# Performance work log

Hardware: AMD Instinct MI355X
Metric: run time of the kernel (lower is better)

The kernel has to match this reference:

```python
"""One inference step of a hybrid Griffin/Hawk-style decoder trunk (DEPTH layers) for two request groups that share the same weights.

Per layer (pre-norm, plain residual):
  h = x + W_o( sigmoid(g_lru) * (LRU_branch @ W_lru_out) + sigmoid(g_attn) * (ATTN_branch @ W_attn_out) )
  out = h + (relu(rmsnorm(h) @ W_up))^2 @ W_down
where rmsnorm(x) @ W_in is ONE combined projection whose columns are split into
[lru x-branch | lru gelu gate | q | k | v | merge gate lru | merge gate attn].
  LRU branch : width-4 causal depthwise conv -> RG-LRU (block-diagonal gates, scan over positions) -> * gelu(gate)
  ATTN branch: sliding-window (WINDOW past keys + self) GQA with ALiBi and learned per-head sinks,
               computed in banded 128-query blocks; the 16 meta tokens are global keys (always visible, no ALiBi penalty).
A final RMSNorm follows the stack. 16 learned meta tokens are prepended to prompt sequences (dropped from y_prompt).

Inputs:
  x_prompt (BATCH, SEQ, D_MODEL); x_sample (DEC_BATCH, DEC_SEQ, D_MODEL)
  cache_meta_k / cache_meta_v (DEPTH, DEC_BATCH, N_META, N_KV_HEADS, HEAD_DIM)
  cache_win_k / cache_win_v   (DEPTH, DEC_BATCH, CW, N_KV_HEADS, HEAD_DIM), CW = min(WINDOW, PAST_LEN),
                              rows at positions PAST_LEN-CW .. PAST_LEN-1
  state_conv (DEPTH, DEC_BATCH, CONV_W-1, LRU_WIDTH); state_h (DEPTH, DEC_BATCH, LRU_WIDTH)
  weights (leading DEPTH axis except meta_tokens (N_META, D_MODEL) and final_norm_g (D_MODEL,)).
Returns tuple:
  y_prompt (BATCH, SEQ, D_MODEL), y_sample (DEC_BATCH, DEC_SEQ, D_MODEL),
  meta_k_prompt, meta_v_prompt (DEPTH, BATCH, N_META, N_KV_HEADS, HEAD_DIM),
  win_k_prompt, win_v_prompt   (DEPTH, BATCH, CW, N_KV_HEADS, HEAD_DIM),
  conv_prompt (DEPTH, BATCH, CONV_W-1, LRU_WIDTH), h_prompt (DEPTH, BATCH, LRU_WIDTH),
  win_k_sample, win_v_sample   (DEPTH, DEC_BATCH, CW, N_KV_HEADS, HEAD_DIM),
  conv_sample (DEPTH, DEC_BATCH, CONV_W-1, LRU_WIDTH), h_sample (DEPTH, DEC_BATCH, LRU_WIDTH)
"""
import functools
import jax, jax.numpy as jnp
from jax import lax

D_MODEL = 2048
BATCH = 1
SEQ = 16384
DEPTH = 1
DEC_BATCH = 128
DEC_SEQ = 1
PAST_LEN = 16384

N_META = 16
LRU_WIDTH = 1024
N_LRU_BLOCKS = 8
LRU_BLOCK = LRU_WIDTH // N_LRU_BLOCKS
CONV_W = 4
LRU_C = 8.0
N_HEADS = 16
N_KV_HEADS = 4
HEAD_DIM = 64
GROUP = N_HEADS // N_KV_HEADS
ATTN_WIDTH = N_HEADS * HEAD_DIM
KV_WIDTH = N_KV_HEADS * HEAD_DIM
WINDOW = 128
BLOCK = 128
D_FF = 4 * D_MODEL
EPS = 1e-6
NEG_INF = -1e30
SPLIT_IDX = (LRU_WIDTH, 2 * LRU_WIDTH, 2 * LRU_WIDTH + ATTN_WIDTH, 2 * LRU_WIDTH + ATTN_WIDTH + KV_WIDTH, 2 * LRU_WIDTH + ATTN_WIDTH + 2 * KV_WIDTH, 2 * LRU_WIDTH + ATTN_WIDTH + 2 * KV_WIDTH + D_MODEL)
IN_WIDTH = SPLIT_IDX[-1] + D_MODEL


def rms_norm(x, g):
    xf = x.astype(jnp.float32)
    y = xf * lax.rsqrt(jnp.mean(xf * xf, axis=-1, keepdims=True) + EPS) * g.astype(jnp.float32)
    return y.astype(x.dtype)


def alibi_slopes():
    return 2.0 ** (-8.0 * jnp.arange(1, N_HEADS + 1, dtype=jnp.float32) / N_HEADS)


def sink_attention(q, k, v, dist, valid, sinks):
    qf = q.astype(jnp.float32) * (HEAD_DIM ** -0.5)
    s = jnp.einsum('...qhgd,...khd->...hgqk', qf, k.astype(jnp.float32))
    slopes = alibi_slopes().reshape(N_KV_HEADS, GROUP, 1, 1)
    s = jnp.where(valid, s - slopes * dist, NEG_INF)
    sink = sinks.astype(jnp.float32).reshape(N_KV_HEADS, GROUP, 1, 1)
    m = jnp.maximum(jnp.max(s, axis=-1, keepdims=True), sink)
    e = jnp.exp(s - m)
    p = e / (jnp.sum(e, axis=-1, keepdims=True) + jnp.exp(sink - m))
    o = jnp.einsum('...hgqk,...khd->...qhgd', p, v.astype(jnp.float32))
    return o.astype(q.dtype)


def prompt_attention(q, k, v, sinks, cache_len):
    B, T = q.shape[0], q.shape[1]
    pad = (-T) % BLOCK
    Tp = T + pad
    nb = Tp // BLOCK
    qb = jnp.pad(q, ((0, 0), (pad, 0), (0, 0), (0, 0), (0, 0))).reshape(B, nb, BLOCK, N_KV_HEADS, GROUP, HEAD_DIM)

    def band(a):
        ext = jnp.pad(a, ((0, 0), (pad + BLOCK, 0), (0, 0), (0, 0)))
        prev = ext[:, :Tp].reshape(B, nb, BLOCK, N_KV_HEADS, HEAD_DIM)
        cur = ext[:, BLOCK:].reshape(B, nb, BLOCK, N_KV_HEADS, HEAD_DIM)
        meta = jnp.broadcast_to(a[:, None, :N_META], (B, nb, N_META, N_KV_HEADS, HEAD_DIM))
        return jnp.concatenate([meta, prev, cur], axis=2)

    kb, vb = band(k), band(v)
    r = jnp.arange(BLOCK)[:, None]
    c = jnp.arange(2 * BLOCK)[None, :]
    blk = jnp.arange(nb)[:, None, None]
    q_pos = blk * BLOCK + r[None] - pad
    k_pos = (blk - 1) * BLOCK + c[None] - pad
    d = q_pos - k_pos
    band_valid = (d >= 0) & (d <= WINDOW) & (k_pos >= N_META)
    meta_valid = q_pos >= jnp.arange(N_META)
    valid = jnp.concatenate([meta_valid, band_valid], axis=-1)[:, None, None]
    dist = jnp.concatenate([jnp.zeros((BLOCK, N_META), jnp.int32), r + BLOCK - c], axis=-1).astype(jnp.float32)
    o = sink_attention(qb, kb, vb, dist, valid, sinks)
    o = o.reshape(B, Tp, ATTN_WIDTH)[:, pad:]
    return o, (k[:, :N_META], v[:, :N_META], k[:, T - cache_len:], v[:, T - cache_len:])


def sample_attention(q, k, v, meta_k, meta_v, win_k, win_v, sinks):
    B, S = q.shape[0], q.shape[1]
    Lb = win_k.shape[1]
    kw = jnp.concatenate([win_k.astype(k.dtype), k], axis=1)
    vw = jnp.concatenate([win_v.astype(v.dtype), v], axis=1)
    kc = jnp.concatenate([meta_k.astype(k.dtype), kw], axis=1)
    vc = jnp.concatenate([meta_v.astype(v.dtype), vw], axis=1)
    i = jnp.arange(S)[:, None]
    j = jnp.arange(Lb + S)[None, :]
    d = i + Lb - j
    k_pos = PAST_LEN - Lb + j
    band_valid = (d >= 0) & (d <= WINDOW) & (k_pos >= N_META)
    valid = jnp.concatenate([jnp.ones((S, N_META), bool), band_valid], axis=-1)
    dist = jnp.concatenate([jnp.zeros((S, N_META), jnp.int32), d], axis=-1).astype(jnp.float32)
    o = sink_attention(q, kc, vc, dist, valid, sinks).reshape(B, S, ATTN_WIDTH)
    return o, (kw[:, -Lb:], vw[:, -Lb:])


def causal_conv(x_ext, w, b):
    L = x_ext.shape[1] - (CONV_W - 1)
    y = x_ext[:, 0:L] * w[0]
    for t in range(1, CONV_W):
        y = y + x_ext[:, t:t + L] * w[t]
    return y + b


def block_diag(x, w, b):
    B, L = x.shape[0], x.shape[1]
    y = jnp.einsum('blni,nij->blnj', x.reshape(B, L, N_LRU_BLOCKS, LRU_BLOCK), w)
    return y.reshape(B, L, LRU_WIDTH) + b


def rg_lru(xc, h0, w_gx, b_gx, w_ga, b_ga, a_param):
    gate_x = jax.nn.sigmoid(block_diag(xc, w_gx, b_gx)).astype(jnp.float32)
    gate_a = jax.nn.sigmoid(block_diag(xc, w_ga, b_ga)).astype(jnp.float32)
    log_a = -LRU_C * gate_a * jax.nn.softplus(-a_param.astype(jnp.float32))
    a = jnp.exp(log_a)
    b = jnp.sqrt(-jnp.expm1(2.0 * log_a)) * gate_x * xc.astype(jnp.float32)

    def step(h, ab):
        a_t, b_t = ab
        h = a_t * h + b_t
        return h, h

    h_last, hs = lax.scan(step, h0.astype(jnp.float32), (jnp.swapaxes(a, 0, 1), jnp.swapaxes(b, 0, 1)))
    return jnp.swapaxes(hs, 0, 1).astype(xc.dtype), h_last.astype(h0.dtype)


def trunk_layer(x, conv_prev, h0, attend, norm1_g, w_in, conv_w, conv_b, w_gate_x, b_gate_x, w_gate_a, b_gate_a,
                lru_a_param, w_lru_out, w_attn_out, w_o, norm2_g, w_mlp_up, w_mlp_down):
    B, L = x.shape[0], x.shape[1]
    xn = rms_norm(x, norm1_g)
    proj = xn @ w_in
    xb, yb, q, k, v, g_lru, g_attn = jnp.split(proj, SPLIT_IDX, axis=-1)
    x_ext = jnp.concatenate([conv_prev.astype(xb.dtype), xb], axis=1)
    xc = causal_conv(x_ext, conv_w, conv_b)
    hs, h_last = rg_lru(xc, h0, w_gate_x, b_gate_x, w_gate_a, b_gate_a, lru_a_param)
    lru_out = jax.nn.gelu(yb) * hs
    q = q.reshape(B, L, N_KV_HEADS, GROUP, HEAD_DIM)
    k = k.reshape(B, L, N_KV_HEADS, HEAD_DIM)
    v = v.reshape(B, L, N_KV_HEADS, HEAD_DIM)
    attn_out, attn_state = attend(q, k, v)
    merged = jax.nn.sigmoid(g_lru) * (lru_out @ w_lru_out) + jax.nn.sigmoid(g_attn) * (attn_out @ w_attn_out)
    h = x + merged @ w_o
    u = jnp.square(jax.nn.relu(rms_norm(h, norm2_g) @ w_mlp_up))
    out = h + u @ w_mlp_down
    return out, x_ext[:, -(CONV_W - 1):], h_last, attn_state


def setup_inputs(seed: int = 0) -> dict:
    key = jax.random.key(seed)
    ks = jax.random.split(key, 32)
    cw = min(WINDOW, PAST_LEN)

    def nrm(k, shape, scale):
        return jax.random.normal(k, shape, jnp.float32) * scale

    u = jax.random.uniform(ks[14], (DEPTH, LRU_WIDTH), jnp.float32, 0.9, 0.999)
    s = u ** (1.0 / LRU_C)
    lru_a_param = jnp.log(s) - jnp.log1p(-s)
    return {
        "x_prompt": nrm(ks[0], (BATCH, SEQ, D_MODEL), 1.0),
        "x_sample": nrm(ks[1], (DEC_BATCH, DEC_SEQ, D_MODEL), 1.0),
        "cache_meta_k": nrm(ks[2], (DEPTH, DEC_BATCH, N_META, N_KV_HEADS, HEAD_DIM), 1.0),
        "cache_meta_v": nrm(ks[3], (DEPTH, DEC_BATCH, N_META, N_KV_HEADS, HEAD_DIM), 1.0),
        "cache_win_k": nrm(ks[4], (DEPTH, DEC_BATCH, cw, N_KV_HEADS, HEAD_DIM), 1.0),
        "cache_win_v": nrm(ks[5], (DEPTH, DEC_BATCH, cw, N_KV_HEADS, HEAD_DIM), 1.0),
        "state_conv": nrm(ks[6], (DEPTH, DEC_BATCH, CONV_W - 1, LRU_WIDTH), 1.0),
        "state_h": nrm(ks[7], (DEPTH, DEC_BATCH, LRU_WIDTH), 0.5),
        "meta_tokens": nrm(ks[8], (N_META, D_MODEL), 1.0),
        "norm1_g": 1.0 + nrm(ks[9], (DEPTH, D_MODEL), 0.02),
        "w_in": nrm(ks[10], (DEPTH, D_MODEL, IN_WIDTH), D_MODEL ** -0.5),
        "conv_w": nrm(ks[11], (DEPTH, CONV_W, LRU_WIDTH), CONV_W ** -0.5),
        "conv_b": nrm(ks[12], (DEPTH, LRU_WIDTH), 0.02),
        "w_gate_x": nrm(ks[13], (DEPTH, N_LRU_BLOCKS, LRU_BLOCK, LRU_BLOCK), LRU_BLOCK ** -0.5),
        "b_gate_x": nrm(ks[15], (DEPTH, LRU_WIDTH), 0.02),
        "w_gate_a": nrm(ks[16], (DEPTH, N_LRU_BLOCKS, LRU_BLOCK, LRU_BLOCK), LRU_BLOCK ** -0.5),
        "b_gate_a": nrm(ks[17], (DEPTH, LRU_WIDTH), 0.02),
        "lru_a_param": lru_a_param,
        "attn_sinks": nrm(ks[18], (DEPTH, N_HEADS), 0.5),
        "w_lru_out": nrm(ks[19], (DEPTH, LRU_WIDTH, D_MODEL), LRU_WIDTH ** -0.5),
        "w_attn_out": nrm(ks[20], (DEPTH, ATTN_WIDTH, D_MODEL), ATTN_WIDTH ** -0.5),
        "w_o": nrm(ks[21], (DEPTH, D_MODEL, D_MODEL), D_MODEL ** -0.5),
        "norm2_g": 1.0 + nrm(ks[22], (DEPTH, D_MODEL), 0.02),
        "w_mlp_up": nrm(ks[23], (DEPTH, D_MODEL, D_FF), D_MODEL ** -0.5),
        "w_mlp_down": nrm(ks[24], (DEPTH, D_FF, D_MODEL), D_FF ** -0.5),
        "final_norm_g": 1.0 + nrm(ks[25], (D_MODEL,), 0.02),
    }


def reference(x_prompt, x_sample, cache_meta_k, cache_meta_v, cache_win_k, cache_win_v, state_conv, state_h,
              meta_tokens, norm1_g, w_in, conv_w, conv_b, w_gate_x, b_gate_x, w_gate_a, b_gate_a, lru_a_param,
              attn_sinks, w_lru_out, w_attn_out, w_o, norm2_g, w_mlp_up, w_mlp_down, final_norm_g):
    B = x_prompt.shape[0]
    cw = min(WINDOW, PAST_LEN)
    xp = jnp.concatenate([jnp.broadcast_to(meta_tokens.astype(x_prompt.dtype)[None], (B, N_META, D_MODEL)), x_prompt], axis=1)
    xs = x_sample
    p_mk, p_mv, p_wk, p_wv, p_conv, p_h = [], [], [], [], [], []
    s_wk, s_wv, s_conv, s_h = [], [], [], []
    for l in range(DEPTH):
        lp = (norm1_g[l], w_in[l], conv_w[l], conv_b[l], w_gate_x[l], b_gate_x[l], w_gate_a[l], b_gate_a[l],
              lru_a_param[l], w_lru_out[l], w_attn_out[l], w_o[l], norm2_g[l], w_mlp_up[l], w_mlp_down[l])
        attend_p = functools.partial(prompt_attention, sinks=attn_sinks[l], cache_len=cw)
        conv0 = jnp.zeros((B, CONV_W - 1, LRU_WIDTH), xp.dtype)
        h0 = jnp.zeros((B, LRU_WIDTH), state_h.dtype)
        xp, conv_p, h_p, (mk, mv, wk, wv) = trunk_layer(xp, conv0, h0, attend_p, *lp)
        p_mk.append(mk)
        p_mv.append(mv)
        p_wk.append(wk)
        p_wv.append(wv)
        p_conv.append(conv_p)
        p_h.append(h_p)
        attend_s = functools.partial(sample_attention, meta_k=cache_meta_k[l], meta_v=cache_meta_v[l],
                                     win_k=cache_win_k[l], win_v=cache_win_v[l], sinks=attn_sinks[l])
        xs, conv_s, h_s, (wk_s, wv_s) = trunk_layer(xs, state_conv[l], state_h[l], attend_s, *lp)
        s_wk.append(wk_s)
        s_wv.append(wv_s)
        s_conv.append(conv_s)
        s_h.append(h_s)
    y_prompt = rms_norm(xp, final_norm_g)[:, N_META:]
    y_sample = rms_norm(xs, final_norm_g)
    return (y_prompt, y_sample, jnp.stack(p_mk), jnp.stack(p_mv), jnp.stack(p_wk), jnp.stack(p_wv), jnp.stack(p_conv), jnp.stack(p_h), jnp.stack(s_wk), jnp.stack(s_wv), jnp.stack(s_conv), jnp.stack(s_h))
```

## Files before the change

### kernel.hip

```cpp
#include <hip/hip_runtime.h>
#include <hip/hip_cooperative_groups.h>
#include <cstdio>
#include <cstdint>
namespace cg = cooperative_groups;

#ifndef MK_N_LAUNCHES
#define MK_N_LAUNCHES 1
#endif
constexpr int N_PHASES = 9;

namespace pg8 {
#define PG8_LAS __attribute__((address_space(3)))
typedef unsigned short bf16_t;
typedef short bf16x8 __attribute__((ext_vector_type(8)));
typedef float f32x4 __attribute__((ext_vector_type(4)));
typedef unsigned u32x4 __attribute__((ext_vector_type(4)));
constexpr int BM = 256, BK = 64, HALF = 128, HTB = HALF * BK * 2, STAGE_BYTES = 8 * HTB, NXCD = 8, WGM = 8;

__host__ __device__ __forceinline__ int lds_byte(int r, int c) { const int st = (r >> 4) * 2 + (c >> 5), rr = r & 15, cc = c & 31, ob = rr * 64 + cc * 2; return st * 1024 + (ob ^ (((ob >> 9) & 1) << 5)); }
__host__ __device__ __forceinline__ void stage_rc(int b, int& R, int& C) { const int st = b / 1024, sb = b % 1024, swz = sb ^ (((sb >> 9) & 1) << 5); R = (st >> 1) * 16 + swz / 64; C = (st & 1) * 32 + (swz % 64) / 2; }
__host__ __device__ __forceinline__ int perm32(int rho) { const int n = rho >> 4, i = rho & 15; return 8 * (i >> 2) + 4 * n + (i & 3); }

struct Unit { int pm, pn, kind; };
struct Gemm { const bf16_t* A; const bf16_t* Bt; int M, N, K; };

struct StaticOrder {
    int nM, nN, nwg, G, c;
    __host__ __device__ void init(int M, int N, int G_, int c_) { nM = M / BM; nN = N / BM; nwg = nM * nN; G = G_; c = c_; }
    __host__ __device__ bool next(int i, Unit& u) const {
        const long L = (long)i * G + c; if (L >= nwg) return false;
        int wgid = (int)L; { const int q = nwg / NXCD, r = nwg % NXCD, xcd = wgid % NXCD, off = wgid / NXCD; wgid = (xcd < r ? xcd * (q + 1) : r * (q + 1) + (xcd - r) * q) + off; }
        const int nig = WGM * nN, gid = wgid / nig, fm = gid * WGM, gsz = (nM - fm) < WGM ? (nM - fm) : WGM;
        u.pm = fm + ((wgid % nig) % gsz); u.pn = (wgid % nig) / gsz; u.kind = 0; return true;
    }
    __device__ __forceinline__ const char* a_tile(const Gemm& g, const Unit& u, size_t tstep) const { return (const char*)g.A + (size_t)u.pm * tstep; }
    __device__ __forceinline__ const char* b_tile(const Gemm& g, const Unit& u, size_t tstep) const { return (const char*)g.Bt + (size_t)u.pn * tstep; }
    __device__ __forceinline__ void a_ready(const Unit&) const {}
    __device__ __forceinline__ void done(const Unit&) const {}
};
struct ProjOrder : StaticOrder {
    int n1, vtile;
    __host__ __device__ bool next(int i, Unit& u) const {
        const long L = (long)i * G + c; if (L < nwg) return StaticOrder::next(i, u);
        if (L >= nwg + n1) return false;
        u.pm = 0; u.pn = (int)(L - nwg); u.kind = 1; return true;
    }
    __device__ __forceinline__ const char* a_tile(const Gemm& g, const Unit& u, size_t tstep) const { return u.kind ? (const char*)g.Bt + (size_t)vtile * tstep : (const char*)g.A + (size_t)u.pm * tstep; }
    __device__ __forceinline__ const char* b_tile(const Gemm& g, const Unit& u, size_t tstep) const { return u.kind ? (const char*)g.A + (size_t)u.pn * tstep : (const char*)g.Bt + (size_t)u.pn * tstep; }
};

typedef float f32x2_t __attribute__((ext_vector_type(2))); typedef __bf16 bf16x2_t __attribute__((ext_vector_type(2)));
__device__ __forceinline__ unsigned cvt_pk_bf16(float lo, float hi) { f32x2_t v = {lo, hi}; bf16x2_t b = __builtin_convertvector(v, bf16x2_t); return __builtin_bit_cast(unsigned, b); }
__device__ __forceinline__ float bf_lo(unsigned w) { return __uint_as_float(w << 16); }
__device__ __forceinline__ float bf_hi(unsigned w) { return __uint_as_float(w & 0xffff0000u); }
__device__ __forceinline__ float sigmoidf_(float x) { return __builtin_amdgcn_rcpf(1.0f + __builtin_amdgcn_exp2f(-1.4426950408889634f * x)); }

struct EpiProj {
    static constexpr bool PERM = true;
    bf16_t* O0; int ldc0; bf16_t* O1; int ldc1;
    __device__ __forceinline__ void operator()(const f32x4 (&acc)[2][2][4][2], const Unit& u, int wr, int wc, int fr, int fq) const {
        bf16_t* O = u.kind ? O1 : O0; const int ldc = u.kind ? ldc1 : ldc0;
        const int row0 = u.pm * BM + wr * 64 + fr; const int col0 = u.pn * BM + wc * 32 + 8 * fq;
#pragma unroll
        for (int ai = 0; ai < 2; ++ai)
#pragma unroll
            for (int m = 0; m < 4; ++m) { bf16_t* rowp = O + (size_t)(row0 + ai * HALF + m * 16) * ldc + col0;
#pragma unroll
                for (int bj = 0; bj < 2; ++bj) { const f32x4 v0 = acc[ai][bj][m][0], v1 = acc[ai][bj][m][1];
                    u32x4 w; w.x = cvt_pk_bf16(v0[0], v0[1]); w.y = cvt_pk_bf16(v0[2], v0[3]); w.z = cvt_pk_bf16(v1[0], v1[1]); w.w = cvt_pk_bf16(v1[2], v1[3]);
                    *(u32x4*)(rowp + bj * HALF) = w; } }
    }
};
struct BigBuf { float* main; float* tail;
    __device__ __forceinline__ float* tile(int pm) const { return pm < 64 ? main + (size_t)pm * 256 * 2048 : tail; } };
struct BigBufC { const float* main; const float* tail;
    __device__ __forceinline__ const float* tile(int pm) const { return pm < 64 ? main + (size_t)pm * 256 * 2048 : tail; } };

struct EpiGateF32 {
    static constexpr bool PERM = true;
    BigBuf T; const bf16_t* gate; int gld;
    __device__ __forceinline__ void operator()(const f32x4 (&acc)[2][2][4][2], const Unit& u, int wr, int wc, int fr, int fq) const {
        const int rl0 = wr * 64 + fr; const int col0 = u.pn * BM + wc * 32 + 8 * fq; float* tb = T.tile(u.pm);
#pragma unroll
        for (int ai = 0; ai < 2; ++ai)
#pragma unroll
            for (int m = 0; m < 4; ++m) { const int rl = rl0 + ai * HALF + m * 16; const bf16_t* gp = gate + (size_t)(u.pm * BM + rl) * gld + col0; float* tp = tb + (size_t)rl * 2048 + col0;
#pragma unroll
                for (int bj = 0; bj < 2; ++bj) { const u32x4 g = *(const u32x4*)(gp + bj * HALF); const f32x4 v0 = acc[ai][bj][m][0], v1 = acc[ai][bj][m][1];
                    f32x4 o0, o1;
                    o0[0] = sigmoidf_(bf_lo(g.x)) * v0[0]; o0[1] = sigmoidf_(bf_hi(g.x)) * v0[1]; o0[2] = sigmoidf_(bf_lo(g.y)) * v0[2]; o0[3] = sigmoidf_(bf_hi(g.y)) * v0[3];
                    o1[0] = sigmoidf_(bf_lo(g.z)) * v1[0]; o1[1] = sigmoidf_(bf_hi(g.z)) * v1[1]; o1[2] = sigmoidf_(bf_lo(g.w)) * v1[2]; o1[3] = sigmoidf_(bf_hi(g.w)) * v1[3];
                    *(f32x4*)(tp + bj * HALF) = o0; *(f32x4*)(tp + bj * HALF + 4) = o1; }
                if (m & 1) asm volatile("" ::: "memory"); }
    }
};
struct EpiMerge {
    static constexpr bool PERM = true;
    BigBufC T; const bf16_t* gate; int gld; bf16_t* O;
    __device__ __forceinline__ void operator()(const f32x4 (&acc)[2][2][4][2], const Unit& u, int wr, int wc, int fr, int fq) const {
        const int rl0 = wr * 64 + fr; const int col0 = u.pn * BM + wc * 32 + 8 * fq; const float* tb = T.tile(u.pm);
#pragma unroll
        for (int ai = 0; ai < 2; ++ai)
#pragma unroll
            for (int m = 0; m < 4; ++m) { const int rl = rl0 + ai * HALF + m * 16; const size_t grow = (size_t)(u.pm * BM + rl);
                const bf16_t* gp = gate + grow * gld + col0; const float* tp = tb + (size_t)rl * 2048 + col0; bf16_t* op = O + grow * 2048 + col0;
#pragma unroll
                for (int bj = 0; bj < 2; ++bj) { const u32x4 g = *(const u32x4*)(gp + bj * HALF); const f32x4 t0 = *(const f32x4*)(tp + bj * HALF), t1 = *(const f32x4*)(tp + bj * HALF + 4);
                    const f32x4 v0 = acc[ai][bj][m][0], v1 = acc[ai][bj][m][1];
                    f32x4 o0, o1;
                    o0[0] = sigmoidf_(bf_lo(g.x)) * v0[0] + t0[0]; o0[1] = sigmoidf_(bf_hi(g.x)) * v0[1] + t0[1]; o0[2] = sigmoidf_(bf_lo(g.y)) * v0[2] + t0[2]; o0[3] = sigmoidf_(bf_hi(g.y)) * v0[3] + t0[3];
                    o1[0] = sigmoidf_(bf_lo(g.z)) * v1[0] + t1[0]; o1[1] = sigmoidf_(bf_hi(g.z)) * v1[1] + t1[1]; o1[2] = sigmoidf_(bf_lo(g.w)) * v1[2] + t1[2]; o1[3] = sigmoidf_(bf_hi(g.w)) * v1[3] + t1[3];
                    u32x4 w; w.x = cvt_pk_bf16(o0[0], o0[1]); w.y = cvt_pk_bf16(o0[2], o0[3]); w.z = cvt_pk_bf16(o1[0], o1[1]); w.w = cvt_pk_bf16(o1[2], o1[3]);
                    *(u32x4*)(op + bj * HALF) = w; }
                if (m & 1) asm volatile("" ::: "memory"); }
    }
};
struct EpiResid {
    static constexpr bool PERM = true;
    BigBufC X; BigBuf Hh; bf16_t* HB; float* ss;
    __device__ __forceinline__ void operator()(const f32x4 (&acc)[2][2][4][2], const Unit& u, int wr, int wc, int fr, int fq) const {
        const int rl0 = wr * 64 + fr; const int col0 = u.pn * BM + wc * 32 + 8 * fq; const float* xb = X.tile(u.pm); float* hb_ = Hh.tile(u.pm);
#pragma unroll
        for (int ai = 0; ai < 2; ++ai)
#pragma unroll
            for (int m = 0; m < 4; ++m) { const int rl = rl0 + ai * HALF + m * 16; const size_t grow = (size_t)(u.pm * BM + rl);
                const float* xp = xb + (size_t)rl * 2048 + col0; float* hp = hb_ + (size_t)rl * 2048 + col0; bf16_t* op = HB + grow * 2048 + col0; float q = 0.f;
#pragma unroll
                for (int bj = 0; bj < 2; ++bj) { const f32x4 x0 = *(const f32x4*)(xp + bj * HALF), x1 = *(const f32x4*)(xp + bj * HALF + 4);
                    const f32x4 o0 = acc[ai][bj][m][0] + x0, o1 = acc[ai][bj][m][1] + x1;
                    q += (o0[0] * o0[0] + o0[1] * o0[1]) + (o0[2] * o0[2] + o0[3] * o0[3]) + (o1[0] * o1[0] + o1[1] * o1[1]) + (o1[2] * o1[2] + o1[3] * o1[3]);
                    *(f32x4*)(hp + bj * HALF) = o0; *(f32x4*)(hp + bj * HALF + 4) = o1;
                    u32x4 w; w.x = cvt_pk_bf16(o0[0], o0[1]); w.y = cvt_pk_bf16(o0[2], o0[3]); w.z = cvt_pk_bf16(o1[0], o1[1]); w.w = cvt_pk_bf16(o1[2], o1[3]);
                    *(u32x4*)(op + bj * HALF) = w; }
                q += __shfl_xor(q, 16); q += __shfl_xor(q, 32);
                if (fq == 0) atomicAdd(ss + grow, q);
                if (m & 1) asm volatile("" ::: "memory"); }
    }
};
struct EpiUp {
    static constexpr bool PERM = true;
    const float* ss; bf16_t* O;
    __device__ __forceinline__ void operator()(const f32x4 (&acc)[2][2][4][2], const Unit& u, int wr, int wc, int fr, int fq) const {
        const int row0 = u.pm * BM + wr * 64 + fr; const int col0 = u.pn * BM + wc * 32 + 8 * fq;
        float rs[2][4];
#pragma unroll
        for (int ai = 0; ai < 2; ++ai)
#pragma unroll
            for (int m = 0; m < 4; ++m) rs[ai][m] = __builtin_amdgcn_rsqf(ss[row0 + ai * HALF + m * 16] * (1.0f / 2048.0f) + 1e-6f);
#pragma unroll
        for (int ai = 0; ai < 2; ++ai)
#pragma unroll
            for (int m = 0; m < 4; ++m) { bf16_t* rowp = O + (size_t)(row0 + ai * HALF + m * 16) * 8192 + col0; const float r = rs[ai][m];
#pragma unroll
                for (int bj = 0; bj < 2; ++bj) { f32x4 v0 = acc[ai][bj][m][0] * r, v1 = acc[ai][bj][m][1] * r;
#pragma unroll
                    for (int j = 0; j < 4; ++j) { const float a = fmaxf(v0[j], 0.f), b = fmaxf(v1[j], 0.f); v0[j] = a * a; v1[j] = b * b; }
                    u32x4 w; w.x = cvt_pk_bf16(v0[0], v0[1]); w.y = cvt_pk_bf16(v0[2], v0[3]); w.z = cvt_pk_bf16(v1[0], v1[1]); w.w = cvt_pk_bf16(v1[2], v1[3]);
                    *(u32x4*)(rowp + bj * HALF) = w; } }
    }
};
struct EpiDown {
    static constexpr bool PERM = true;
    BigBuf Hh;
    __device__ __forceinline__ void operator()(const f32x4 (&acc)[2][2][4][2], const Unit& u, int wr, int wc, int fr, int fq) const {
        const int rl0 = wr * 64 + fr; const int col0 = u.pn * BM + wc * 32 + 8 * fq; float* hb_ = Hh.tile(u.pm);
#pragma unroll
        for (int ai = 0; ai < 2; ++ai)
#pragma unroll
            for (int m = 0; m < 4; ++m) { const int rl = rl0 + ai * HALF + m * 16; float* hp = hb_ + (size_t)rl * 2048 + col0;
#pragma unroll
                for (int bj = 0; bj < 2; ++bj) { const f32x4 x0 = *(const f32x4*)(hp + bj * HALF), x1 = *(const f32x4*)(hp + bj * HALF + 4);
                    *(f32x4*)(hp + bj * HALF) = acc[ai][bj][m][0] + x0; *(f32x4*)(hp + bj * HALF + 4) = acc[ai][bj][m][1] + x1; }
                if (m & 1) asm volatile("" ::: "memory"); }
    }
};

template <class Epi, class Sched, bool ALIGN_EPI = false, bool SP2 = false>
__device__ __forceinline__ void gemm_phase(PG8_LAS unsigned char* lds, const Gemm g, const Sched& S, const Epi& E) {
    const int tid = threadIdx.x, wid = __builtin_amdgcn_readfirstlane(tid >> 6), lane = tid & 63, wr = wid >> 2, wc = wid & 3, fr = lane & 15, fq = lane >> 4;
    const int K = g.K, nt = K / BK;
    unsigned voffA[2], voffB[2];
#pragma unroll
    for (int i = 0; i < 2; ++i) { int R, C; stage_rc(tid * 16 + i * 8192, R, C); const int Rb = Epi::PERM ? ((R & ~31) + perm32(R & 31)) : R;
        voffA[i] = (unsigned)(R * K + C) * 2u; voffB[i] = (unsigned)(Rb * K + C) * 2u; }
    const size_t kstep = (size_t)(BK * 2);
    const size_t hstep = (size_t)HALF * K * 2;
    const size_t tstep = 2 * hstep;
    const unsigned ldsw = (unsigned)wid * 1024u;
    const int aoff = lds_byte(wr * 64 + fr, fq * 8), boff = lds_byte(wc * 32 + fr, fq * 8);
#define PG8_SA(b, h) (((b) * 2 + (h)) * HTB)
#define PG8_SB(b, h) ((4 + (b) * 2 + (h)) * HTB)
#define PG8_STAGE(bufoff, gbase, voff) do { _Pragma("unroll") for (int _i = 0; _i < 2; ++_i) \
        __builtin_amdgcn_global_load_lds((const unsigned*)((const char*)(gbase) + (voff)[_i]), (PG8_LAS unsigned*)(lds + (bufoff) + ldsw + _i * 8192), 16, 0, 0); } while (0)
#define PG8_LDA(dst, b, h) do { _Pragma("unroll") for (int m = 0; m < 4; ++m) _Pragma("unroll") for (int k = 0; k < 2; ++k) dst[m][k] = *(const PG8_LAS bf16x8*)(lds + PG8_SA(b, h) + aoff + m * 2048 + k * 1024); } while (0)
#define PG8_LDB(dst, b, h) do { _Pragma("unroll") for (int n = 0; n < 2; ++n) _Pragma("unroll") for (int k = 0; k < 2; ++k) dst[n][k] = *(const PG8_LAS bf16x8*)(lds + PG8_SB(b, h) + boff + n * 2048 + k * 1024); } while (0)
#define PG8_MMA(ai, bj, At, Bt) do { __builtin_amdgcn_s_setprio(1); _Pragma("unroll") for (int m = 0; m < 4; ++m) _Pragma("unroll") for (int n = 0; n < 2; ++n) _Pragma("unroll") for (int k = 0; k < 2; ++k) \
        acc[ai][bj][m][n] = __builtin_amdgcn_mfma_f32_16x16x32_bf16(Bt[n][k], At[m][k], acc[ai][bj][m][n], 0, 0, 0); __builtin_amdgcn_s_setprio(0); } while (0)
#define PG8_WAIT_V(n) asm volatile("s_waitcnt vmcnt(" #n ")" ::: "memory")
#define PG8_WAIT_L(n) asm volatile("s_waitcnt lgkmcnt(" #n ")" ::: "memory")
#define PG8_BAR __builtin_amdgcn_s_barrier()
#define PG8_SCHED __builtin_amdgcn_sched_barrier(0)
    Unit cur, nxt; int ui = 0;
    if (!S.next(0, cur)) return;
    f32x4 acc[2][2][4][2];
#pragma unroll
    for (int a = 0; a < 2; ++a)
#pragma unroll
        for (int b = 0; b < 2; ++b)
#pragma unroll
            for (int m = 0; m < 4; ++m)
#pragma unroll
                for (int n = 0; n < 2; ++n) acc[a][b][m][n] = (f32x4){0.f, 0.f, 0.f, 0.f};
    bf16x8 At[4][2], B0[2][2], B1[2][2];
    const char* cA = S.a_tile(g, cur, tstep); const char* cB = S.b_tile(g, cur, tstep);
    S.a_ready(cur);
    if constexpr (SP2) {
        PG8_STAGE(PG8_SB(0, 0), cB, voffB); PG8_STAGE(PG8_SB(0, 1), cB + hstep, voffB); PG8_STAGE(PG8_SA(0, 0), cA, voffA); PG8_STAGE(PG8_SA(0, 1), cA + hstep, voffA);
        if (wr == 1) PG8_BAR;
        PG8_WAIT_V(2); PG8_BAR;
        PG8_STAGE(PG8_SB(1, 0), cB + kstep, voffB); PG8_STAGE(PG8_SA(1, 0), cA + kstep, voffA); PG8_STAGE(PG8_SB(1, 1), cB + hstep + kstep, voffB);
        PG8_WAIT_V(6); PG8_BAR;
    } else {
        PG8_STAGE(PG8_SB(0, 0), cB, voffB); PG8_STAGE(PG8_SA(0, 0), cA, voffA); PG8_STAGE(PG8_SB(0, 1), cB + hstep, voffB); PG8_STAGE(PG8_SA(0, 1), cA + hstep, voffA);
        if (wr == 1) PG8_BAR;
        PG8_WAIT_V(4); PG8_BAR;
        PG8_STAGE(PG8_SB(1, 0), cB + kstep, voffB); PG8_STAGE(PG8_SA(1, 0), cA + kstep, voffA); PG8_STAGE(PG8_SB(1, 1), cB + hstep + kstep, voffB);
        PG8_WAIT_V(6); PG8_BAR;
    }
    for (;;) {
        const bool has_next = S.next(ui + 1, nxt);
        const char* nA = has_next ? S.a_tile(g, nxt, tstep) : cA; const char* nB = has_next ? S.b_tile(g, nxt, tstep) : cB;
        for (int t = 0; t < nt; t += 2) {
            const bool last = (t == nt - 2);
            const char* a1 = cA + (size_t)(t + 1) * kstep;
            const char* a2 = last ? nA : cA + (size_t)(t + 2) * kstep; const char* b2 = last ? nB : cB + (size_t)(t + 2) * kstep;
            const char* a3 = a2 + kstep; const char* b3 = b2 + kstep;
            if (last && has_next) S.a_ready(nxt);
            if constexpr (SP2) {
            PG8_LDB(B0, 0, 0); PG8_LDB(B1, 0, 1); PG8_SCHED; PG8_LDA(At, 0, 0); PG8_STAGE(PG8_SA(1, 1), a1 + hstep, voffA);
            PG8_WAIT_V(8); PG8_WAIT_L(0); PG8_BAR; PG8_MMA(0, 0, At, B0); PG8_MMA(0, 1, At, B1); PG8_BAR; PG8_SCHED;
            PG8_LDA(At, 0, 1); PG8_STAGE(PG8_SB(0, 0), b2, voffB); PG8_STAGE(PG8_SB(0, 1), b2 + hstep, voffB); PG8_STAGE(PG8_SA(0, 0), a2, voffA);
            PG8_WAIT_V(8); PG8_WAIT_L(0); PG8_BAR; PG8_MMA(1, 0, At, B0); PG8_MMA(1, 1, At, B1); PG8_BAR; PG8_SCHED;
            PG8_LDB(B0, 1, 0); PG8_LDB(B1, 1, 1); PG8_SCHED; PG8_LDA(At, 1, 0); PG8_STAGE(PG8_SA(0, 1), a2 + hstep, voffA);
            PG8_WAIT_V(8); PG8_WAIT_L(0); PG8_BAR; PG8_MMA(0, 0, At, B0); PG8_MMA(0, 1, At, B1); PG8_BAR; PG8_SCHED;
            PG8_LDA(At, 1, 1); PG8_STAGE(PG8_SB(1, 0), b3, voffB); PG8_STAGE(PG8_SB(1, 1), b3 + hstep, voffB); PG8_STAGE(PG8_SA(1, 0), a3, voffA);
            PG8_WAIT_V(8); PG8_WAIT_L(0); PG8_BAR; PG8_MMA(1, 0, At, B0); PG8_MMA(1, 1, At, B1); PG8_BAR; PG8_SCHED;
            } else {
            PG8_LDB(B0, 0, 0); PG8_SCHED; PG8_LDA(At, 0, 0); PG8_STAGE(PG8_SA(1, 1), a1 + hstep, voffA);
            PG8_WAIT_L(8); PG8_BAR; PG8_WAIT_L(0); PG8_MMA(0, 0, At, B0); PG8_BAR; PG8_SCHED;
            PG8_LDB(B1, 0, 1); PG8_STAGE(PG8_SB(0, 0), b2, voffB);
            PG8_BAR; PG8_WAIT_L(0); PG8_MMA(0, 1, At, B1); PG8_BAR;
            PG8_LDA(At, 0, 1); PG8_STAGE(PG8_SA(0, 0), a2, voffA);
            PG8_BAR; PG8_WAIT_L(0); PG8_MMA(1, 0, At, B0); PG8_BAR; PG8_SCHED;
            PG8_STAGE(PG8_SB(0, 1), b2 + hstep, voffB);
            PG8_WAIT_V(6); PG8_BAR; PG8_MMA(1, 1, At, B1); PG8_BAR;
            PG8_LDB(B0, 1, 0); PG8_SCHED; PG8_LDA(At, 1, 0); PG8_STAGE(PG8_SA(0, 1), a2 + hstep, voffA);
            PG8_WAIT_L(8); PG8_BAR; PG8_WAIT_L(0); PG8_MMA(0, 0, At, B0); PG8_BAR; PG8_SCHED;
            PG8_LDB(B1, 1, 1); PG8_STAGE(PG8_SB(1, 0), b3, voffB);
            PG8_BAR; PG8_WAIT_L(0); PG8_MMA(0, 1, At, B1); PG8_BAR;
            PG8_LDA(At, 1, 1); PG8_STAGE(PG8_SA(1, 0), a3, voffA);
            PG8_BAR; PG8_WAIT_L(0); PG8_MMA(1, 0, At, B0); PG8_BAR; PG8_SCHED;
            PG8_STAGE(PG8_SB(1, 1), b3 + hstep, voffB);
            PG8_WAIT_V(6); PG8_BAR; PG8_MMA(1, 1, At, B1); PG8_BAR;
            }
        }
        if constexpr (ALIGN_EPI) { if (wr == 0) PG8_BAR; }
        E(acc, cur, wr, wc, fr, fq); S.done(cur);
        if (!has_next) break;
#pragma unroll
        for (int a = 0; a < 2; ++a)
#pragma unroll
            for (int b = 0; b < 2; ++b)
#pragma unroll
                for (int m = 0; m < 4; ++m)
#pragma unroll
                    for (int n = 0; n < 2; ++n) acc[a][b][m][n] = (f32x4){0.f, 0.f, 0.f, 0.f};
        cur = nxt; cA = nA; cB = nB; ++ui;
        if constexpr (ALIGN_EPI) { if (wr == 1) PG8_BAR; }
    }
    PG8_WAIT_V(0);
    if constexpr (!ALIGN_EPI) { if (wr == 0) PG8_BAR; }
    PG8_BAR;
#undef PG8_SA
#undef PG8_SB
#undef PG8_STAGE
#undef PG8_LDA
#undef PG8_LDB
#undef PG8_MMA
#undef PG8_WAIT_V
#undef PG8_WAIT_L
#undef PG8_BAR
#undef PG8_SCHED
}
}

typedef unsigned short bf16;
typedef float f32x4 __attribute__((ext_vector_type(4)));
typedef float f32x16 __attribute__((ext_vector_type(16)));
typedef short bf16x8 __attribute__((ext_vector_type(8)));
typedef unsigned u32x4 __attribute__((ext_vector_type(4)));
typedef unsigned u32x2 __attribute__((ext_vector_type(2)));
#define LAS __attribute__((address_space(3)))
#define DI __device__ __forceinline__

constexpr int DM = 2048, TX = 16384, NMETA = 16, NSAMP = 128, MROWS = 16640;
constexpr int ROW_SAMP = 16384, ROW_META = 16512, ROW_PAD = 16528;
constexpr int LRUW = 1024, INW = 7680, DFF = 8192, NWAVES = 8;
constexpr int C_XB = 0, C_YB = 1024, C_Q = 2048, C_K = 3072, C_V = 3328, C_GL = 3584, C_GA = 5632;
constexpr float RMS_EPS = 1e-6f, LOG2E = 1.4426950408889634f;
constexpr size_t O_Y = 0, O_YS = 33554432, O_MK = 33816576, O_MV = 33820672, O_WK = 33824768, O_WV = 33857536, O_CONV = 33890304, O_H = 33893376,
                 O_WKS = 33894400, O_WVS = 38088704, O_CONVS = 42283008, O_HS = 42676224, O_END = 42807296;
constexpr size_t MiB = 1u << 20;
constexpr size_t WS_WO = 1 * MiB, WS_WUP = 9 * MiB, WS_WDN = 41 * MiB, WS_WLRU = 73 * MiB, WS_WATT = 77 * MiB, WS_WG = 81 * MiB;
constexpr size_t WS_PROJ = 82 * MiB;
constexpr size_t WS_U = 82 * MiB;
constexpr size_t WS_B = 342 * MiB;
constexpr size_t WS_LRUO = WS_B, WS_ATTO = WS_B + (size_t)MROWS * 1024 * 2;
constexpr size_t WS_C = 407 * MiB;
constexpr size_t WS_WIN = WS_C, WS_VT = WS_C + 30 * MiB;
constexpr size_t WS_TAILF = 472 * MiB, WS_XTAIL = 474 * MiB, WS_AGG = 476 * MiB, WS_SS = 479 * MiB, WS_END = 480 * MiB;
constexpr int NCHUNK_SEQ = 257;
constexpr int LDS_BYTES = 147456;

struct Args { const float* in[26]; float* out; unsigned char* ws; int ph_lo, ph_hi; };

DI float bf2f(bf16 x) { return __uint_as_float((unsigned)x << 16); }
DI float bflo(unsigned w) { return __uint_as_float(w << 16); }
DI float bfhi(unsigned w) { return __uint_as_float(w & 0xffff0000u); }
DI unsigned pk2(float lo, float hi) { return pg8::cvt_pk_bf16(lo, hi); }
DI float wave_sum(float v) {
#pragma unroll
    for (int o = 1; o < 64; o <<= 1) v += __shfl_xor(v, o);
    return v;
}
DI float wave_max(float v) {
#pragma unroll
    for (int o = 1; o < 64; o <<= 1) v = fmaxf(v, __shfl_xor(v, o));
    return v;
}
DI float sigm(float x) { return __builtin_amdgcn_rcpf(1.0f + __builtin_amdgcn_exp2f(-LOG2E * x)); }
DI float gelu_tanh(float x) {
    const float y = 0.7978845608028654f * (x + 0.044715f * x * x * x);
    return x * sigm(2.0f * y);
}
DI float neg_expm1(float x) {
    if (x > -0.125f) { float p = 1.0f / 720.0f; p = p * x + 1.0f / 120.0f; p = p * x + 1.0f / 24.0f; p = p * x + 1.0f / 6.0f; p = p * x + 0.5f; p = p * x + 1.0f; return -(p * x); }
    return 1.0f - __builtin_amdgcn_exp2f(LOG2E * x);
}

DI void p0_transpose_item(const float* W, int K, int N, bf16* WT, int row_off, const float* kscale, LAS float* scr, int item, int lane) {
    const int nblk = N / 32, kb = item / nblk, nb = item % nblk, k0 = 64 * kb, n0 = 32 * nb;
#pragma unroll 8
    for (int i = 0; i < 32; ++i) { const int kk = 2 * i + (lane >> 5); float v = W[(size_t)(k0 + kk) * N + n0 + (lane & 31)]; if (kscale) v *= kscale[k0 + kk]; scr[kk * 33 + (lane & 31)] = v; }
    asm volatile("s_waitcnt lgkmcnt(0)" ::: "memory");
    const int c = lane & 7;
#pragma unroll
    for (int j = 0; j < 4; ++j) { const int n = (lane >> 3) + 8 * j; const LAS float* s = scr + (8 * c) * 33 + n;
        u32x4 o; o.x = pk2(s[0 * 33], s[1 * 33]); o.y = pk2(s[2 * 33], s[3 * 33]); o.z = pk2(s[4 * 33], s[5 * 33]); o.w = pk2(s[6 * 33], s[7 * 33]);
        *(u32x4*)(WT + (size_t)(row_off + n0 + n) * K + k0 + 8 * c) = o; }
    asm volatile("s_waitcnt lgkmcnt(0)" ::: "memory");
}
DI void p0_norm_row(const float* xrow, const float* g, bf16* orow, float* xcopy, int lane) {
    f32x4 v[8]; float s = 0.f;
#pragma unroll
    for (int j = 0; j < 8; ++j) { v[j] = xrow ? *((const f32x4*)xrow + lane + 64 * j) : (f32x4){0.f, 0.f, 0.f, 0.f}; s += (v[j].x * v[j].x + v[j].y * v[j].y) + (v[j].z * v[j].z + v[j].w * v[j].w); }
    if (xcopy) {
#pragma unroll
        for (int j = 0; j < 8; ++j) *((f32x4*)xcopy + lane + 64 * j) = v[j]; }
    const float r = __builtin_amdgcn_rsqf(wave_sum(s) * (1.0f / DM) + RMS_EPS);
#pragma unroll
    for (int j = 0; j < 8; ++j) { const f32x4 gg = *((const f32x4*)g + lane + 64 * j); const f32x4 o = v[j] * r * gg;
        u32x2 w; w.x = pk2(o.x, o.y); w.y = pk2(o.z, o.w); *((u32x2*)orow + lane + 64 * j) = w; }
}

DI int crow(int r, int hi) { return (r & 3) + 8 * (r >> 2) + 4 * hi; }
constexpr int KS_STRIDE = 144, VT_STRIDE = 584, ATT_KS = 0, ATT_VT = 288 * KS_STRIDE  , ATT_LDS = ATT_VT + 64 * VT_STRIDE;
DI void attn_unit(LAS unsigned char* lds, const bf16* proj, const bf16* Vt, bf16* atto, const float* sinks, int qb, int g) {
    const int tid = threadIdx.x, lane = tid & 63, r32 = lane & 31, hi = lane >> 5; const int wave = __builtin_amdgcn_readfirstlane(tid >> 6);
    const int tok0 = 128 * (qb - 1);
    for (int i = tid; i < 288 * 8; i += 512) {
        const int kk = i >> 3, ch = i & 7; u32x4 v = (u32x4){0u, 0u, 0u, 0u};
        if (kk < 272) { int row = (kk < 256) ? tok0 + kk : ROW_META + (kk - 256); if (row < 0) row = 0;
            v = *(const u32x4*)(proj + (size_t)row * INW + C_K + g * 64 + ch * 8); }
        *(LAS u32x4*)(lds + ATT_KS + kk * KS_STRIDE + ch * 16) = v;
    }
    for (int i = tid; i < 64 * 36; i += 512) {
        const int d = i / 36, kc = i - d * 36; u32x4 v = (u32x4){0u, 0u, 0u, 0u};
        if (kc < 34) { const int row = (kc < 32) ? tok0 + 8 * kc : ROW_META + 8 * (kc - 32);
            if (row >= 0) v = *(const u32x4*)(Vt + (size_t)(g * 64 + d) * MROWS + row); }
        LAS u32x2* dst = (LAS u32x2*)(lds + ATT_VT + d * VT_STRIDE + kc * 16);
        dst[0] = (u32x2){v.x, v.y}; dst[1] = (u32x2){v.z, v.w};
    }
    __syncthreads();
    constexpr float C1 = 0.125f * LOG2E;
#pragma unroll 1
    for (int tsk = wave; tsk < 16; tsk += 8) {
        const int hh = tsk & 3, sl = tsk >> 2, h = 4 * g + hh;
        const float sl2 = __builtin_amdgcn_exp2f(-0.5f * (float)(h + 1)) * LOG2E;
        const float sink2 = sinks[h] * LOG2E;
        const int tok = 128 * qb + 32 * sl + r32;
        bf16x8 qf[4];
#pragma unroll
        for (int ks = 0; ks < 4; ++ks) qf[ks] = *(const bf16x8*)(proj + (size_t)tok * INW + C_Q + h * 64 + 16 * ks + 8 * hi);
        f32x16 S[6];
#pragma unroll
        for (int t = 0; t < 6; ++t) {
            const int base = (t < 5) ? 32 * (sl + t) : 256;
            f32x16 a = {};
#pragma unroll
            for (int ks = 0; ks < 4; ++ks) { const bf16x8 kf = *(const LAS bf16x8*)(lds + ATT_KS + (base + r32) * KS_STRIDE + (16 * ks + 8 * hi) * 2);
                a = __builtin_amdgcn_mfma_f32_32x32x16_bf16(kf, qf[ks], a, 0, 0, 0); }
            S[t] = a; __builtin_amdgcn_sched_barrier(0);
        }
        int rb = r32 - 4 * hi; asm volatile("" : "+v"(rb));
        const float negb = -sl2 * (float)rb;
        float mx = sink2;
#pragma unroll
        for (int t = 0; t < 6; ++t) {
            const bool tile_dead = (t < 5) && (qb == 0) && (sl + t < 4);
#pragma unroll
            for (int r = 0; r < 16; ++r) {
                const int cc = (r & 3) + 8 * (r >> 2);
                float v; bool ok;
                if (t < 5) { v = fmaf(S[t][r], C1, fmaf(-sl2, (float)(128 - 32 * t - cc), negb));
                             ok = !tile_dead && (t != 0 || rb <= cc) && (t != 4 || cc <= rb); }
                else { v = S[t][r] * C1; ok = (r < 8); }
                v = ok ? v : -1e30f; S[t][r] = v; mx = fmaxf(mx, v);
            }
        }
        mx = fmaxf(mx, __shfl_xor(mx, 32));
        float sum = 0.f;
#pragma unroll
        for (int t = 0; t < 6; ++t)
#pragma unroll
            for (int r = 0; r < 16; ++r) { const float e = __builtin_amdgcn_exp2f(S[t][r] - mx); S[t][r] = e; sum += e; }
        sum += __shfl_xor(sum, 32);
        const float inv = 1.0f / (sum + __builtin_amdgcn_exp2f(sink2 - mx));
        f32x16 O[2]; O[0] = (f32x16){}; O[1] = (f32x16){};
#pragma unroll
        for (int t = 0; t < 6; ++t) {
            const int base = (t < 5) ? 32 * (sl + t) : 256;
#pragma unroll
            for (int ks = 0; ks < 2; ++ks) {
                u32x4 pw; pw.x = pk2(S[t][8 * ks + 0] * inv, S[t][8 * ks + 1] * inv); pw.y = pk2(S[t][8 * ks + 2] * inv, S[t][8 * ks + 3] * inv);
                pw.z = pk2(S[t][8 * ks + 4] * inv, S[t][8 * ks + 5] * inv); pw.w = pk2(S[t][8 * ks + 6] * inv, S[t][8 * ks + 7] * inv);
                const bf16x8 pb = __builtin_bit_cast(bf16x8, pw);
#pragma unroll
                for (int dt = 0; dt < 2; ++dt) {
                    const LAS unsigned char* vp = lds + ATT_VT + (r32 + 32 * dt) * VT_STRIDE + (base + 16 * ks + 4 * hi) * 2;
                    const u32x2 v0 = *(const LAS u32x2*)vp, v1 = *(const LAS u32x2*)(vp + 16);
                    const u32x4 vw = (u32x4){v0.x, v0.y, v1.x, v1.y};
                    O[dt] = __builtin_amdgcn_mfma_f32_32x32x16_bf16(__builtin_bit_cast(bf16x8, vw), pb, O[dt], 0, 0, 0);
                }
                __builtin_amdgcn_sched_barrier(0);
            }
        }
        bf16* op = atto + (size_t)tok * 1024 + h * 64;
#pragma unroll
        for (int dt = 0; dt < 2; ++dt)
#pragma unroll
            for (int gq = 0; gq < 4; ++gq) { u32x2 w; w.x = pk2(O[dt][4 * gq + 0], O[dt][4 * gq + 1]); w.y = pk2(O[dt][4 * gq + 2], O[dt][4 * gq + 3]);
                *(u32x2*)(op + 32 * dt + 8 * gq + 4 * hi) = w; }
    }
    __syncthreads();
}

constexpr int SA_LDS_PER_WAVE = 4096;
DI void sample_attn_task(LAS unsigned char* wlds, const bf16* proj, const float* cmk, const float* cmv, const float* cwk, const float* cwv, const float* sinks,
                         bf16* atto, float* out_wk, float* out_wv, int b, int g, int lane) {
    LAS float* qs = (LAS float*)wlds; LAS float* sc = (LAS float*)(wlds + 1024);
    const size_t row = (size_t)(ROW_SAMP + b);
#pragma unroll
    for (int hh = 0; hh < 4; ++hh) qs[hh * 64 + lane] = bf2f(proj[row * INW + C_Q + (4 * g + hh) * 64 + lane]);
    asm volatile("s_waitcnt lgkmcnt(0)" ::: "memory");
#pragma unroll 1
    for (int rr = 0; rr < 3; ++rr) {
        const int j = lane + 64 * rr;
        float s0 = 0.f, s1 = 0.f, s2 = 0.f, s3 = 0.f;
        if (j < 145) {
            if (j < 144) {
                const float* kp = (j < 16) ? cmk + ((size_t)(b * 16 + j) * 4 + g) * 64 : cwk + ((size_t)(b * 128 + (j - 16)) * 4 + g) * 64;
                float* okp = (j >= 17) ? out_wk + ((size_t)(b * 128 + (j - 17)) * 4 + g) * 64 : nullptr;
#pragma unroll 4
                for (int d4 = 0; d4 < 16; ++d4) { const f32x4 kv = *((const f32x4*)kp + d4);
                    if (okp) *((f32x4*)okp + d4) = kv;
                    const f32x4 q0 = *(const LAS f32x4*)(qs + 0 * 64 + 4 * d4), q1 = *(const LAS f32x4*)(qs + 1 * 64 + 4 * d4), q2 = *(const LAS f32x4*)(qs + 2 * 64 + 4 * d4), q3 = *(const LAS f32x4*)(qs + 3 * 64 + 4 * d4);
                    s0 += q0.x * kv.x + q0.y * kv.y + q0.z * kv.z + q0.w * kv.w; s1 += q1.x * kv.x + q1.y * kv.y + q1.z * kv.z + q1.w * kv.w;
                    s2 += q2.x * kv.x + q2.y * kv.y + q2.z * kv.z + q2.w * kv.w; s3 += q3.x * kv.x + q3.y * kv.y + q3.z * kv.z + q3.w * kv.w; }
            } else {
                const bf16* kp = proj + row * INW + C_K + g * 64; float* okp = out_wk + ((size_t)(b * 128 + 127) * 4 + g) * 64;
#pragma unroll 4
                for (int d4 = 0; d4 < 16; ++d4) { const u32x2 w = *((const u32x2*)kp + d4); const f32x4 kv = (f32x4){bflo(w.x), bfhi(w.x), bflo(w.y), bfhi(w.y)};
                    *((f32x4*)okp + d4) = kv;
                    const f32x4 q0 = *(const LAS f32x4*)(qs + 0 * 64 + 4 * d4), q1 = *(const LAS f32x4*)(qs + 1 * 64 + 4 * d4), q2 = *(const LAS f32x4*)(qs + 2 * 64 + 4 * d4), q3 = *(const LAS f32x4*)(qs + 3 * 64 + 4 * d4);
                    s0 += q0.x * kv.x + q0.y * kv.y + q0.z * kv.z + q0.w * kv.w; s1 += q1.x * kv.x + q1.y * kv.y + q1.z * kv.z + q1.w * kv.w;
                    s2 += q2.x * kv.x + q2.y * kv.y + q2.z * kv.z + q2.w * kv.w; s3 += q3.x * kv.x + q3.y * kv.y + q3.z * kv.z + q3.w * kv.w; }
            }
            const float dist = (j < 16) ? 0.f : (float)(144 - j);
            const float b0 = __builtin_amdgcn_exp2f(-0.5f * (float)(4 * g + 1)), b1 = __builtin_amdgcn_exp2f(-0.5f * (float)(4 * g + 2)), b2 = __builtin_amdgcn_exp2f(-0.5f * (float)(4 * g + 3)), b3 = __builtin_amdgcn_exp2f(-0.5f * (float)(4 * g + 4));
            sc[0 * 160 + j] = s0 * 0.125f - b0 * dist; sc[1 * 160 + j] = s1 * 0.125f - b1 * dist; sc[2 * 160 + j] = s2 * 0.125f - b2 * dist; sc[3 * 160 + j] = s3 * 0.125f - b3 * dist;
        }
    }
    asm volatile("s_waitcnt lgkmcnt(0)" ::: "memory");
#pragma unroll
    for (int hh = 0; hh < 4; ++hh) {
        const float sink = sinks[4 * g + hh];
        float v[3]; float mx = sink;
#pragma unroll
        for (int rr = 0; rr < 3; ++rr) { const int j = lane + 64 * rr; v[rr] = (j < 145) ? sc[hh * 160 + j] : -1e30f; mx = fmaxf(mx, v[rr]); }
        mx = wave_max(mx);
        float sum = 0.f;
#pragma unroll
        for (int rr = 0; rr < 3; ++rr) { v[rr] = __builtin_amdgcn_exp2f((v[rr] - mx) * LOG2E); sum += v[rr]; }
        sum = wave_sum(sum);
        const float inv = 1.0f / (sum + __builtin_amdgcn_exp2f((sink - mx) * LOG2E));
#pragma unroll
        for (int rr = 0; rr < 3; ++rr) { const int j = lane + 64 * rr; if (j < 145) sc[hh * 160 + j] = v[rr] * inv; }
    }
    asm volatile("s_waitcnt lgkmcnt(0)" ::: "memory");
    float o0 = 0.f, o1 = 0.f, o2 = 0.f, o3 = 0.f;
#pragma unroll 4
    for (int j = 0; j < 144; ++j) {
        const float* vp = (j < 16) ? cmv + ((size_t)(b * 16 + j) * 4 + g) * 64 : cwv + ((size_t)(b * 128 + (j - 16)) * 4 + g) * 64;
        const float vv = vp[lane];
        if (j >= 17) out_wv[((size_t)(b * 128 + (j - 17)) * 4 + g) * 64 + lane] = vv;
        o0 += sc[0 * 160 + j] * vv; o1 += sc[1 * 160 + j] * vv; o2 += sc[2 * 160 + j] * vv; o3 += sc[3 * 160 + j] * vv;
    }
    { const float vv = bf2f(proj[row * INW + C_V + g * 64 + lane]);
      out_wv[((size_t)(b * 128 + 127) * 4 + g) * 64 + lane] = vv;
      o0 += sc[0 * 160 + 144] * vv; o1 += sc[1 * 160 + 144] * vv; o2 += sc[2 * 160 + 144] * vv; o3 += sc[3 * 160 + 144] * vv; }
    bf16* op = atto + row * 1024 + (4 * g) * 64 + lane;
    op[0] = (bf16)(pk2(o0, 0.f) & 0xffffu); op[64] = (bf16)(pk2(o1, 0.f) & 0xffffu); op[128] = (bf16)(pk2(o2, 0.f) & 0xffffu); op[192] = (bf16)(pk2(o3, 0.f) & 0xffffu);
    asm volatile("s_waitcnt lgkmcnt(0)" ::: "memory");
}


constexpr int SK_KC = 512, SK_STRIDE = 1040, SK_BUF = 32 * SK_STRIDE;
template <class F> DI void skinny_task(LAS unsigned char* lds, const bf16* A, int lda, const bf16* Wt, int ldw, int n0, int k0, int klen, F epi) {
    const int tid = threadIdx.x, lane = tid & 63, l15 = lane & 15, kq = lane >> 4; const int wave = __builtin_amdgcn_readfirstlane(tid >> 6);
    typedef float f32x4v __attribute__((ext_vector_type(4)));
    const int wcol = tid >> 4, wpart = tid & 15;
    const bf16* wsrc = Wt + (size_t)(n0 + wcol) * ldw + k0 + wpart * 8;
    const bf16* asrc = A + (size_t)(16 * wave + l15) * lda + k0 + 8 * kq;
    const int nch = klen / SK_KC;
    u32x4 wreg[4];
#pragma unroll
    for (int i = 0; i < 4; ++i) wreg[i] = *(const u32x4*)(wsrc + i * 128);
#pragma unroll
    for (int i = 0; i < 4; ++i) *(LAS u32x4*)(lds + wcol * SK_STRIDE + (wpart + 16 * i) * 16) = wreg[i];
    __syncthreads();
    f32x4v acc0 = {0.f, 0.f, 0.f, 0.f}, acc1 = {0.f, 0.f, 0.f, 0.f};
#pragma unroll 1
    for (int c = 0; c < nch; ++c) {
        const bool more = (c + 1 < nch);
        if (more) {
#pragma unroll
            for (int i = 0; i < 4; ++i) wreg[i] = *(const u32x4*)(wsrc + (size_t)(c + 1) * SK_KC + i * 128); }
        bf16x8 af[16];
#pragma unroll
        for (int sI = 0; sI < 16; ++sI) af[sI] = *(const bf16x8*)(asrc + (size_t)c * SK_KC + 32 * sI);
        const LAS unsigned char* wb = lds + (c & 1) * SK_BUF;
#pragma unroll
        for (int sI = 0; sI < 16; ++sI) {
            const bf16x8 b0 = *(const LAS bf16x8*)(wb + l15 * SK_STRIDE + (32 * sI + 8 * kq) * 2);
            const bf16x8 b1 = *(const LAS bf16x8*)(wb + (16 + l15) * SK_STRIDE + (32 * sI + 8 * kq) * 2);
            acc0 = __builtin_amdgcn_mfma_f32_16x16x32_bf16(af[sI], b0, acc0, 0, 0, 0);
            acc1 = __builtin_amdgcn_mfma_f32_16x16x32_bf16(af[sI], b1, acc1, 0, 0, 0);
        }
        if (more) {
#pragma unroll
            for (int i = 0; i < 4; ++i) *(LAS u32x4*)(lds + ((c + 1) & 1) * SK_BUF + wcol * SK_STRIDE + (wpart + 16 * i) * 16) = wreg[i]; }
        __syncthreads();
    }
#pragma unroll
    for (int r = 0; r < 4; ++r) { const int row = 16 * wave + 4 * kq + r; epi(row, n0 + l15, acc0[r]); epi(row, n0 + 16 + l15, acc1[r]); }
}

constexpr int LRU_G = 0;
constexpr int LRU_XCF = 65536;
constexpr int LRU_XCB = 98304;
constexpr int LRU_CARRY = 115712;
constexpr int LRU_LDS = 119808;
struct LruP { const bf16* proj; const bf16* wg; const float* conv_w; const float* conv_b; const float* bgx; const float* bga; const float* aparam;
              const float* state_conv; const float* state_h; float* agg; bf16* lruo; float* out_hs; };
template <int MODE>
DI void lru_unit(LAS unsigned char* lds, const LruP& P, int seqc  , int n, const LAS float* carry) {
    const int tid = threadIdx.x, lane = tid & 63; const int wave = __builtin_amdgcn_readfirstlane(tid >> 6);
    LAS float* G = (LAS float*)(lds + LRU_G); LAS float* XE = G; LAS float* XCF = (LAS float*)(lds + LRU_XCF);
    const int nrows = (MODE != 2 && seqc == 0) ? 16 : 64;
    const int row0 = (MODE == 2) ? ROW_SAMP + 64 * seqc : (seqc == 0 ? ROW_META : 64 * (seqc - 1));
    const int ch = tid & 127, cg = n * 128 + ch;
    if (MODE != 2) {
        for (int i = tid; i < 67 * 128; i += 512) { const int e = i >> 7; int t = e - 3; float v = 0.f;
            if (t < nrows) { int row = -1;
                if (seqc == 0) { if (t >= 0) row = ROW_META + t; }
                else { const int tokn = 64 * (seqc - 1) + t; row = (tokn >= 0) ? tokn : ROW_META + 16 + tokn; }
                if (row >= 0) v = bf2f(P.proj[(size_t)row * INW + C_XB + n * 128 + (i & 127)]); }
            XE[i] = v; }
        __syncthreads();
    }
    { const float w0 = P.conv_w[0 * LRUW + cg], w1 = P.conv_w[1 * LRUW + cg], w2 = P.conv_w[2 * LRUW + cg], w3 = P.conv_w[3 * LRUW + cg], cb = P.conv_b[cg];
      float xc[16];
#pragma unroll
      for (int k = 0; k < 16; ++k) { const int t = (tid >> 7) + 4 * k;
          if (MODE != 2) xc[k] = w0 * XE[(t + 0) * 128 + ch] + w1 * XE[(t + 1) * 128 + ch] + w2 * XE[(t + 2) * 128 + ch] + w3 * XE[(t + 3) * 128 + ch] + cb;
          else { const int b = 64 * seqc + t; const float* scp = P.state_conv + (size_t)b * 3 * LRUW + cg;
                 xc[k] = w0 * scp[0] + w1 * scp[LRUW] + w2 * scp[2 * LRUW] + w3 * bf2f(P.proj[(size_t)(row0 + t) * INW + C_XB + cg]) + cb; } }
      if (MODE != 2) __syncthreads();
#pragma unroll
      for (int k = 0; k < 16; ++k) { const int t = (tid >> 7) + 4 * k; const float v = (t < nrows) ? xc[k] : 0.f; XCF[t * 128 + ch] = v;
          *(LAS bf16*)(lds + LRU_XCB + t * 272 + ch * 2) = (bf16)(pk2(v, 0.f) & 0xffffu); } }
    __syncthreads();
    { const int r32 = lane & 31, hi = lane >> 5;
      f32x16 acc0 = {}, acc1 = {};
      const bf16* wp = P.wg + ((size_t)(n * 256 + 32 * wave + r32)) * 128 + 8 * hi;
#pragma unroll
      for (int ks = 0; ks < 8; ++ks) {
          const bf16x8 bw = *(const bf16x8*)(wp + 16 * ks);
          const bf16x8 a0 = *(const LAS bf16x8*)(lds + LRU_XCB + r32 * 272 + (16 * ks + 8 * hi) * 2);
          const bf16x8 a1 = *(const LAS bf16x8*)(lds + LRU_XCB + (r32 + 32) * 272 + (16 * ks + 8 * hi) * 2);
          acc0 = __builtin_amdgcn_mfma_f32_32x32x16_bf16(a0, bw, acc0, 0, 0, 0);
          acc1 = __builtin_amdgcn_mfma_f32_32x32x16_bf16(a1, bw, acc1, 0, 0, 0);
      }
      const int col = 32 * wave + r32;
      const float bias = (wave < 4) ? P.bgx[n * 128 + col] : P.bga[n * 128 + col - 128];
#pragma unroll
      for (int r = 0; r < 16; ++r) { const int t = crow(r, hi); G[t * 256 + col] = sigm(acc0[r] + bias); G[(t + 32) * 256 + col] = sigm(acc1[r] + bias); }
    }
    __syncthreads();
    { const float ap = P.aparam[cg]; const float ex = __expf(-ap);
      const float sp = (ex < 0.03f) ? ex * (1.0f - ex * (0.5f - ex * (0.333333333f - ex * (0.25f - ex * 0.2f)))) : logf(1.0f + ex);
#pragma unroll
      for (int k = 0; k < 16; ++k) { const int t = (tid >> 7) + 4 * k;
          const float gx = G[t * 256 + ch], ga = G[t * 256 + 128 + ch], xc = XCF[t * 128 + ch];
          const float loga = -8.0f * ga * sp; const float a = __builtin_amdgcn_exp2f(LOG2E * loga); const float bb = sqrtf(neg_expm1(2.0f * loga)) * gx * xc;
          G[t * 256 + ch] = a; G[t * 256 + 128 + ch] = bb; } }
    __syncthreads();
    if (MODE == 0) {
        if (tid < 128) { float h = 0.f, p = 1.f;
            for (int t = 0; t < nrows; ++t) { const float a = G[t * 256 + ch], bb = G[t * 256 + 128 + ch]; h = a * h + bb; p *= a; }
            P.agg[((size_t)seqc * 2 + 0) * LRUW + cg] = p; P.agg[((size_t)seqc * 2 + 1) * LRUW + cg] = h; }
    } else if (MODE == 1) {
        if (tid < 128) { float h = carry[ch];
            for (int t = 0; t < 64; ++t) { const float a = G[t * 256 + ch], bb = G[t * 256 + 128 + ch]; h = a * h + bb; G[t * 256 + ch] = h; } }
        __syncthreads();
    } else {
#pragma unroll
        for (int k = 0; k < 16; ++k) { const int t = (tid >> 7) + 4 * k; const int b = 64 * seqc + t;
            const float h = G[t * 256 + ch] * P.state_h[(size_t)b * LRUW + cg] + G[t * 256 + 128 + ch]; G[t * 256 + ch] = h; P.out_hs[(size_t)b * LRUW + cg] = h; }
        __syncthreads();
    }
    if (MODE != 0) {
        for (int i = tid; i < 64 * 16; i += 512) { const int t = i >> 4, c8 = (i & 15) * 8; const size_t row = (size_t)(row0 + t);
            const u32x4 y = *(const u32x4*)(P.proj + row * INW + C_YB + n * 128 + c8);
            const f32x4 h0 = *(const LAS f32x4*)(G + t * 256 + c8), h1 = *(const LAS f32x4*)(G + t * 256 + c8 + 4);
            u32x4 w; w.x = pk2(gelu_tanh(bflo(y.x)) * h0.x, gelu_tanh(bfhi(y.x)) * h0.y); w.y = pk2(gelu_tanh(bflo(y.y)) * h0.z, gelu_tanh(bfhi(y.y)) * h0.w);
            w.z = pk2(gelu_tanh(bflo(y.z)) * h1.x, gelu_tanh(bfhi(y.z)) * h1.y); w.w = pk2(gelu_tanh(bflo(y.w)) * h1.z, gelu_tanh(bfhi(y.w)) * h1.w);
            *(u32x4*)(P.lruo + row * 1024 + n * 128 + c8) = w; }
    }
    __syncthreads();
}


#define RLX_AGENT __ATOMIC_RELAXED, __HIP_MEMORY_SCOPE_AGENT
#define XB_TMO      128
#define XB_XCNT(j)  (256  + 64 * (j))
#define XB_XSUB(j)  (1280 + 64 * (j))
#define XB_XGEN(j)  (2304 + 64 * (j))
#define XB_TOP      3328
#define XB_TOPGEN   3392
#define XCD_BAR_WORDS 3456
#define XB_SPIN_CAP (1u << 18)
DI unsigned xb_ld(unsigned* p)              { return __hip_atomic_load(p, __ATOMIC_RELAXED, __HIP_MEMORY_SCOPE_AGENT); }
DI unsigned xb_add(unsigned* p, unsigned v) { return __hip_atomic_fetch_add(p, v, __ATOMIC_RELAXED, __HIP_MEMORY_SCOPE_AGENT); }
DI unsigned xb_xcc_id() { return (unsigned)__builtin_amdgcn_s_getreg((3 << 11) | 20) & 0xFu; }
#define XB_SPIN(cond, bar) do { unsigned _sp = 0; while (cond) { __builtin_amdgcn_s_sleep(1); \
    if ((++_sp & 255u) == 0u) { if (xb_ld(&(bar)[XB_TMO])) break; if (_sp > XB_SPIN_CAP) { atomicAdd(&(bar)[XB_TMO], 1u); break; } } } } while (0)
struct XcdBarrier { unsigned* bar; unsigned x; volatile LAS unsigned* st; };
DI XcdBarrier xcd_barrier_post(unsigned* bar, volatile LAS unsigned* st) {
    XcdBarrier b; b.bar = bar; b.x = xb_xcc_id(); b.st = st;
    if (threadIdx.x == 0) (void)xb_add(&bar[XB_XCNT(b.x)], 1u);
    return b;
}
DI void xcd_barrier_complete(unsigned* bar, unsigned x, unsigned& nloc, unsigned& nx) {
    const unsigned Gn = gridDim.x * gridDim.y * gridDim.z;
    unsigned sum, cnt, mine, sp = 0u;
    for (;;) {
        sum = 0u; cnt = 0u; mine = 0u;
#pragma unroll
        for (unsigned j = 0; j < 16; ++j) { const unsigned c = xb_ld(&bar[XB_XCNT(j)]); sum += c; cnt += (c > 0u) ? 1u : 0u; mine = (j == x) ? c : mine; }
        if (sum == Gn) break;
        __builtin_amdgcn_s_sleep(1);
        if ((++sp & 255u) == 0u) { if (xb_ld(&bar[XB_TMO])) break; if (sp > XB_SPIN_CAP) { atomicAdd(&bar[XB_TMO], 1u); break; } }
    }
    nloc = mine > 0u ? mine : 1u; nx = cnt > 0u ? cnt : 1u;
}
DI void xcd_barrier(const XcdBarrier& b) {
    asm volatile("s_waitcnt vmcnt(0)" ::: "memory");
    __syncthreads();
    if (threadIdx.x == 0) {
        unsigned* bar = b.bar;
        __builtin_amdgcn_s_waitcnt(0);
        unsigned nloc = b.st[0], nx = b.st[1];
        if (nloc == 0u) { xcd_barrier_complete(bar, b.x, nloc, nx); b.st[0] = nloc; b.st[1] = nx; }
        const unsigned old = xb_add(&bar[XB_XSUB(b.x)], 1u);
        const unsigned gen = old / nloc;
        if (old + 1u == (gen + 1u) * nloc) {
            __builtin_amdgcn_fence(__ATOMIC_RELEASE, "agent");
            asm volatile("s_waitcnt vmcnt(0)" ::: "memory");
            const unsigned og = xb_add(&bar[XB_TOP], 1u);
            const unsigned tg = og / nx;
            if (og + 1u == (tg + 1u) * nx) xb_add(&bar[XB_TOPGEN], 1u);
            else XB_SPIN(xb_ld(&bar[XB_TOPGEN]) == tg, bar);
            __builtin_amdgcn_fence(__ATOMIC_ACQUIRE, "agent");
            xb_add(&bar[XB_XGEN(b.x)], 1u);
            asm volatile("s_waitcnt vmcnt(0)" ::: "memory");
        } else {
            XB_SPIN(xb_ld(&bar[XB_XGEN(b.x)]) == gen, bar);
            __builtin_amdgcn_fence(__ATOMIC_ACQUIRE, "agent");
            asm volatile("s_waitcnt vmcnt(0)" ::: "memory");
        }
    }
    __syncthreads();
}
constexpr int MISC_OFF = 131072 + 320;
constexpr size_t WS_CTL = 0, CTL_ZERO_BYTES = 65536;
constexpr int CW_BAR = 4096;

__global__ void __launch_bounds__(NWAVES * 64, 2) griffin_fwd(Args args) {
    extern __shared__ __attribute__((aligned(16))) unsigned char lds_raw[];
    LAS unsigned char* lds = (LAS unsigned char*)lds_raw;
    const int tid = threadIdx.x, lane = tid & 63; const int wave = __builtin_amdgcn_readfirstlane(tid >> 6);
#define G ((int)gridDim.x)
#define bx ((int)blockIdx.x)
#define gw (bx * NWAVES + wave)
#define NGW (G * NWAVES)
#define ws (args.ws)
#define out (args.out)
#define x_prompt (args.in[0])
#define x_sample (args.in[1])
#define Wo_t ((bf16*)(ws + WS_WO))
#define Wup_t ((bf16*)(ws + WS_WUP))
#define Wdn_t ((bf16*)(ws + WS_WDN))
#define Wlru_t ((bf16*)(ws + WS_WLRU))
#define Watt_t ((bf16*)(ws + WS_WATT))
#define Wg_t ((bf16*)(ws + WS_WG))
#define Win_t ((bf16*)(ws + WS_WIN))
#define XN ((bf16*)(ws + WS_B))
#define PROJ ((bf16*)(ws + WS_PROJ))
#define VT ((bf16*)(ws + WS_VT))
#define LRUO ((bf16*)(ws + WS_LRUO))
#define ATTO ((bf16*)(ws + WS_ATTO))
#define MERGED ((bf16*)(ws + WS_C))
#define HB ((bf16*)(ws + WS_B))
#define UB ((bf16*)(ws + WS_U))
#define TAILF ((float*)(ws + WS_TAILF))
#define XTAIL ((float*)(ws + WS_XTAIL))
#define AGG ((float*)(ws + WS_AGG))
#define SS ((float*)(ws + WS_SS))
#define PART ((float*)(ws + WS_C))
    const int lo = args.ph_lo, hi_ph = args.ph_hi;
#if MK_N_LAUNCHES == 1 && !defined(ALL_CG_SYNC)
    if (tid < 32) ((LAS unsigned*)(lds + MISC_OFF))[tid] = 0u;
    __syncthreads();
    const XcdBarrier xbar = xcd_barrier_post((unsigned*)(ws + WS_CTL) + CW_BAR, (volatile LAS unsigned*)(lds + MISC_OFF) + 8);
#endif
#ifndef P2_PARTS
#define P2_PARTS 31
#endif
#ifndef PH_MASK
#define PH_MASK 0x1ff
#endif
#define IN(k) (((PH_MASK >> (k)) & 1) && lo <= (k) && (k) < hi_ph)
#if MK_N_LAUNCHES == 1
#if defined(ALL_CG_SYNC)
#define GRID_BAR(k) do { if (IN(k) && IN((k) + 1)) { cg::this_grid().sync(); } } while (0)
#else
#define GRID_BAR(k) do { if (IN(k) && IN((k) + 1)) { if ((k) == 0) cg::this_grid().sync(); else xcd_barrier(xbar); } } while (0)
#endif
#else
#define GRID_BAR(k) do { } while (0)
#endif

    if (IN(0)) {
        LAS float* scr = (LAS float*)(lds + wave * 16384);
        constexpr int I_IN = 32 * 240, I_O = 32 * 64, I_UP = 32 * 256, I_DN = 128 * 64, I_L = 16 * 64, I_G = 128;
        constexpr int NITEMS = I_IN + I_O + I_UP + I_DN + 2 * I_L + I_G;
        for (int it = gw; it < NITEMS; it += NGW) {
            int r = it;
            if (r < I_IN) { p0_transpose_item(args.in[10], DM, INW, Win_t, 0, nullptr, scr, r, lane); continue; } r -= I_IN;
            if (r < I_O) { p0_transpose_item(args.in[21], DM, DM, Wo_t, 0, nullptr, scr, r, lane); continue; } r -= I_O;
            if (r < I_UP) { p0_transpose_item(args.in[23], DM, DFF, Wup_t, 0, args.in[22], scr, r, lane); continue; } r -= I_UP;
            if (r < I_DN) { p0_transpose_item(args.in[24], DFF, DM, Wdn_t, 0, nullptr, scr, r, lane); continue; } r -= I_DN;
            if (r < I_L) { p0_transpose_item(args.in[19], LRUW, DM, Wlru_t, 0, nullptr, scr, r, lane); continue; } r -= I_L;
            if (r < I_L) { p0_transpose_item(args.in[20], LRUW, DM, Watt_t, 0, nullptr, scr, r, lane); continue; } r -= I_L;
            { const int nb = r >> 4, which = (r >> 3) & 1, sub = r & 7;
              p0_transpose_item((which ? args.in[15] : args.in[13]) + (size_t)nb * 128 * 128, 128, 128, Wg_t + (size_t)nb * 256 * 128, which * 128, nullptr, scr, sub, lane); }
        }
        for (int m = gw; m < MROWS; m += NGW) {
            const float* xr = (m < TX) ? x_prompt + (size_t)m * DM : (m < ROW_META) ? x_sample + (size_t)(m - ROW_SAMP) * DM : (m < ROW_PAD) ? args.in[8] + (size_t)(m - ROW_META) * DM : nullptr;
            p0_norm_row(xr, args.in[9], XN + (size_t)m * DM, (m >= TX) ? XTAIL + (size_t)(m - TX) * DM : nullptr, lane);
        }
        for (int i = bx * 512 + tid; i < MROWS; i += G * 512) SS[i] = 0.f;
    }
    GRID_BAR(0);

    if (IN(1)) {
        pg8::Gemm g{XN, Win_t, MROWS, INW, DM};
        pg8::ProjOrder S; S.init(MROWS, INW, G, bx); S.n1 = MROWS / 256; S.vtile = C_V / 256;
        pg8::EpiProj E{PROJ, INW, VT, MROWS};
        pg8::gemm_phase<pg8::EpiProj, pg8::ProjOrder, true, true>(lds, g, S, E);
    }
    GRID_BAR(1);

    if (IN(2)) {
        if (P2_PARTS & 1) for (int u = bx; u < 512; u += G) attn_unit(lds, PROJ, VT, ATTO, args.in[18], u >> 2, u & 3);
        LruP LP{PROJ, Wg_t, args.in[11], args.in[12], args.in[14], args.in[16], args.in[17], args.in[6], args.in[7], AGG, LRUO, out + O_HS};
        if (P2_PARTS & 2) for (int u = bx; u < NCHUNK_SEQ * 8; u += G) lru_unit<0>(lds, LP, u >> 3, u & 7, nullptr);
        if (P2_PARTS & 4) for (int u = bx; u < 16; u += G) lru_unit<2>(lds, LP, u >> 3, u & 7, nullptr);
        if ((P2_PARTS & 8) && gw < 512) sample_attn_task(lds + wave * SA_LDS_PER_WAVE, PROJ, args.in[2], args.in[3], args.in[4], args.in[5], args.in[18], ATTO, out + O_WKS, out + O_WVS, gw >> 2, gw & 3, lane);
        const int gt = bx * 512 + tid, NT = G * 512;
        for (int i = gt; i < 16 * 256; i += NT) { const int r = i >> 8, c = i & 255; out[O_MK + i] = bf2f(PROJ[(size_t)(ROW_META + r) * INW + C_K + c]); out[O_MV + i] = bf2f(PROJ[(size_t)(ROW_META + r) * INW + C_V + c]); }
        for (int i = gt; i < 128 * 256; i += NT) { const int r = i >> 8, c = i & 255; out[O_WK + i] = bf2f(PROJ[(size_t)(TX - 128 + r) * INW + C_K + c]); out[O_WV + i] = bf2f(PROJ[(size_t)(TX - 128 + r) * INW + C_V + c]); }
        for (int i = gt; i < 3 * 1024; i += NT) { const int r = i >> 10, c = i & 1023; out[O_CONV + i] = bf2f(PROJ[(size_t)(TX - 3 + r) * INW + C_XB + c]); }
        for (int i = gt; i < 128 * 3 * 1024; i += NT) { const int b = i / 3072, r = (i / 1024) % 3, c = i & 1023;
            out[O_CONVS + i] = (r < 2) ? args.in[6][((size_t)b * 3 + r + 1) * LRUW + c] : bf2f(PROJ[(size_t)(ROW_SAMP + b) * INW + C_XB + c]); }
        for (int i = gt; i < 128 * 128; i += NT) { const int row = ROW_META + (i >> 7), c8 = (i & 127) * 8;
            *(u32x4*)(ATTO + (size_t)row * 1024 + c8) = (u32x4){0u, 0u, 0u, 0u}; *(u32x4*)(LRUO + (size_t)row * 1024 + c8) = (u32x4){0u, 0u, 0u, 0u}; }
    }
    GRID_BAR(2);

    if (IN(3)) {
        LruP LP{PROJ, Wg_t, args.in[11], args.in[12], args.in[14], args.in[16], args.in[17], args.in[6], args.in[7], AGG, LRUO, out + O_HS};
        const int n = bx & 7, cb = bx >> 3, cstep = G >> 3;
        LAS float* carry = (LAS float*)(lds + LRU_CARRY);
        if (tid < 128) { float h = 0.f; int nextc = cb, slot = 0;
            for (int k = 0; k < NCHUNK_SEQ; ++k) {
                if (k == nextc + 1) { if (slot < 8) carry[slot * 128 + tid] = h; ++slot; nextc += cstep; }
                const float a = AGG[((size_t)k * 2 + 0) * LRUW + n * 128 + tid], bb = AGG[((size_t)k * 2 + 1) * LRUW + n * 128 + tid]; h = a * h + bb; }
            if (cb == 0) out[O_H + n * 128 + tid] = h; }
        __syncthreads();
        { int slot = 0; for (int c = cb; c < 256; c += cstep, ++slot) lru_unit<1>(lds, LP, c + 1, n, carry + slot * 128); }
        for (int t = bx; t < 64; t += G)
            skinny_task(lds, ATTO + (size_t)ROW_SAMP * 1024, 1024, Watt_t, 1024, 32 * t, 0, 1024, [&](int row, int col, float v) {
                TAILF[(size_t)row * DM + col] = sigm(bf2f(PROJ[(size_t)(ROW_SAMP + row) * INW + C_GA + col])) * v; });
        pg8::Gemm g{ATTO, Watt_t, TX, DM, 1024}; pg8::StaticOrder S; S.init(TX, DM, G, bx);
        pg8::EpiGateF32 E{pg8::BigBuf{out + O_Y, TAILF}, PROJ + C_GA, INW};
        pg8::gemm_phase<pg8::EpiGateF32, pg8::StaticOrder, true, true>(lds, g, S, E);
    }
    GRID_BAR(3);

    if (IN(4)) {
        for (int t = bx; t < 64; t += G)
            skinny_task(lds, LRUO + (size_t)ROW_SAMP * 1024, 1024, Wlru_t, 1024, 32 * t, 0, 1024, [&](int row, int col, float v) {
                const float o = sigm(bf2f(PROJ[(size_t)(ROW_SAMP + row) * INW + C_GL + col])) * v + TAILF[(size_t)row * DM + col];
                MERGED[(size_t)(ROW_SAMP + row) * DM + col] = (bf16)(pk2(o, 0.f) & 0xffffu); });
        pg8::Gemm g{LRUO, Wlru_t, TX, DM, 1024}; pg8::StaticOrder S; S.init(TX, DM, G, bx);
        pg8::EpiMerge E{pg8::BigBufC{out + O_Y, TAILF}, PROJ + C_GL, INW, MERGED};
        pg8::gemm_phase<pg8::EpiMerge, pg8::StaticOrder, true, true>(lds, g, S, E);
    }
    GRID_BAR(4);

    if (IN(5)) {
        for (int t = bx; t < 64; t += G)
            skinny_task(lds, MERGED + (size_t)ROW_SAMP * DM, DM, Wo_t, DM, 32 * t, 0, DM, [&](int row, int col, float v) {
                const float h = XTAIL[(size_t)row * DM + col] + v;
                TAILF[(size_t)row * DM + col] = h; HB[(size_t)(ROW_SAMP + row) * DM + col] = (bf16)(pk2(h, 0.f) & 0xffffu);
                float q = h * h; q += __shfl_xor(q, 1); q += __shfl_xor(q, 2); q += __shfl_xor(q, 4); q += __shfl_xor(q, 8);
                if ((threadIdx.x & 15) == 0) atomicAdd(SS + ROW_SAMP + row, q); });
        pg8::Gemm g{MERGED, Wo_t, TX, DM, DM}; pg8::StaticOrder S; S.init(TX, DM, G, bx);
        pg8::EpiResid E{pg8::BigBufC{x_prompt, XTAIL}, pg8::BigBuf{out + O_Y, TAILF}, HB, SS};
        pg8::gemm_phase<pg8::EpiResid, pg8::StaticOrder, true, true>(lds, g, S, E);
    }
    GRID_BAR(5);

    if (IN(6)) {
        for (int t = bx; t < 256; t += G)
            skinny_task(lds, HB + (size_t)ROW_SAMP * DM, DM, Wup_t, DM, 32 * t, 0, DM, [&](int row, int col, float v) {
                const float a = fmaxf(v * __builtin_amdgcn_rsqf(SS[ROW_SAMP + row] * (1.0f / DM) + RMS_EPS), 0.f);
                UB[(size_t)(ROW_SAMP + row) * DFF + col] = (bf16)(pk2(a * a, 0.f) & 0xffffu); });
        pg8::Gemm g{HB, Wup_t, TX, DFF, DM}; pg8::StaticOrder S; S.init(TX, DFF, G, bx);
        pg8::EpiUp E{SS, UB};
        pg8::gemm_phase<pg8::EpiUp, pg8::StaticOrder, true, true>(lds, g, S, E);
    }
    GRID_BAR(6);

    if (IN(7)) {
        for (int t = bx; t < 256; t += G) { const int ksp = t >> 6;
            skinny_task(lds, UB + (size_t)ROW_SAMP * DFF, DFF, Wdn_t, DFF, 32 * (t & 63), 2048 * ksp, 2048, [&](int row, int col, float v) {
                PART[((size_t)ksp * 128 + row) * DM + col] = v; }); }
        pg8::Gemm g{UB, Wdn_t, TX, DM, DFF}; pg8::StaticOrder S; S.init(TX, DM, G, bx);
        pg8::EpiDown E{pg8::BigBuf{out + O_Y, TAILF}};
        pg8::gemm_phase<pg8::EpiDown, pg8::StaticOrder, true, true>(lds, g, S, E);
    }
    GRID_BAR(7);

    if (IN(8)) {
        const float* gf = args.in[25];
        for (int m = gw; m < TX + NSAMP; m += NGW) {
            const bool smp = (m >= TX);
            const float* src = smp ? TAILF + (size_t)(m - TX) * DM : out + O_Y + (size_t)m * DM;
            float* dst = smp ? out + O_YS + (size_t)(m - TX) * DM : out + O_Y + (size_t)m * DM;
            f32x4 v[8]; float s = 0.f;
#pragma unroll
            for (int j = 0; j < 8; ++j) { v[j] = *((const f32x4*)src + lane + 64 * j);
                if (smp) {
#pragma unroll
                    for (int ks = 0; ks < 4; ++ks) v[j] += *((const f32x4*)(PART + ((size_t)ks * 128 + (m - TX)) * DM) + lane + 64 * j); }
                s += (v[j].x * v[j].x + v[j].y * v[j].y) + (v[j].z * v[j].z + v[j].w * v[j].w); }
            const float r = __builtin_amdgcn_rsqf(wave_sum(s) * (1.0f / DM) + RMS_EPS);
#pragma unroll
            for (int j = 0; j < 8; ++j) { const f32x4 gg = *((const f32x4*)gf + lane + 64 * j); *((f32x4*)dst + lane + 64 * j) = v[j] * r * gg; }
        }
    }
#undef IN
#undef GRID_BAR
#undef G
#undef bx
#undef gw
#undef NGW
#undef ws
#undef out
#undef x_prompt
#undef x_sample
}

extern "C" void kernel_launch(void* const* d_in, const int* in_sizes, int n_in, void* d_out, int out_size, void* d_ws, size_t ws_size, hipStream_t stream) {
    static int grid = 0;
    if (grid == 0) {
        if (n_in != 26 || (size_t)out_size != O_END || ws_size < WS_END) { fprintf(stderr, "kernel_launch: unexpected shapes (n_in %d, out %d, ws %zu)\n", n_in, out_size, ws_size); grid = -1; return; }
        int dev = 0, cus = 0, per_cu = 0;
        if (hipGetDevice(&dev) != hipSuccess || hipDeviceGetAttribute(&cus, hipDeviceAttributeMultiprocessorCount, dev) != hipSuccess) { grid = -1; return; }
        if (hipFuncSetAttribute((const void*)griffin_fwd, hipFuncAttributeMaxDynamicSharedMemorySize, LDS_BYTES) != hipSuccess) { fprintf(stderr, "kernel_launch: hipFuncSetAttribute failed\n"); grid = -1; return; }
        if (hipOccupancyMaxActiveBlocksPerMultiprocessor(&per_cu, (const void*)griffin_fwd, NWAVES * 64, LDS_BYTES) != hipSuccess || per_cu < 1) { fprintf(stderr, "kernel_launch: occupancy query says %d\n", per_cu); (void)hipGetLastError(); grid = -1; return; }
        grid = cus;
        if (grid % 8 != 0 || grid > 256) { fprintf(stderr, "kernel_launch: unexpected CU count %d\n", cus); if (grid > 256) grid = 256; }
    }
    if (grid < 0) return;
    Args a{};
    for (int i = 0; i < 26; ++i) a.in[i] = (const float*)d_in[i];
    a.out = (float*)d_out; a.ws = (unsigned char*)d_ws;
    if (MK_N_LAUNCHES == 1) {
        a.ph_lo = 0; a.ph_hi = N_PHASES;
        if (hipMemsetAsync((char*)d_ws + WS_CTL, 0, CTL_ZERO_BYTES, stream) != hipSuccess) { fprintf(stderr, "kernel_launch: hipMemsetAsync failed\n"); return; }
        void* kargs[] = {&a};
        hipError_t e = hipLaunchCooperativeKernel((const void*)griffin_fwd, dim3(grid), dim3(NWAVES * 64), kargs, LDS_BYTES, stream);
        if (e != hipSuccess) fprintf(stderr, "kernel_launch: cooperative launch failed: %s (grid %d)\n", hipGetErrorString(e), grid);
    } else {
        for (int p = 0; p < N_PHASES; ++p) { a.ph_lo = p; a.ph_hi = p + 1; hipLaunchKernelGGL(griffin_fwd, dim3(grid), dim3(NWAVES * 64), LDS_BYTES, stream, a); }
    }
}
```

Baseline: 2.413 ms.

## Rework sample attention, LRU carry scan, conv loads and add phase-split launch option

Sample attention moves from one wave per (batch, kv-group) to half-block items: 256 threads split the head dimension, combine partial sums with shuffles and reduce through LDS. The LRU phase now computes its cross-chunk carries with a two-level parallel scan of (product, state) pairs instead of one serial 256-step loop per channel. It also preloads the gate weights into registers, vectorises the conv input loads and uses a sliding-window conv. Epilogue compiler barriers now fire on every iteration, and an optional DUP_PHASE path can split the cooperative launch in two. Together these aim to cut serial latency in the small decode and scan sections, at the cost of more syncthreads and higher register pressure.

After: 2.157 ms. 1.12x faster.

```diff
diff --git a/kernel.hip b/kernel.hip
--- a/kernel.hip
+++ b/kernel.hip
@@ -91,7 +91,7 @@
                     o0[0] = sigmoidf_(bf_lo(g.x)) * v0[0]; o0[1] = sigmoidf_(bf_hi(g.x)) * v0[1]; o0[2] = sigmoidf_(bf_lo(g.y)) * v0[2]; o0[3] = sigmoidf_(bf_hi(g.y)) * v0[3];
                     o1[0] = sigmoidf_(bf_lo(g.z)) * v1[0]; o1[1] = sigmoidf_(bf_hi(g.z)) * v1[1]; o1[2] = sigmoidf_(bf_lo(g.w)) * v1[2]; o1[3] = sigmoidf_(bf_hi(g.w)) * v1[3];
                     *(f32x4*)(tp + bj * HALF) = o0; *(f32x4*)(tp + bj * HALF + 4) = o1; }
-                if (m & 1) asm volatile("" ::: "memory"); }
+                asm volatile("" ::: "memory"); }
     }
 };
 struct EpiMerge {
@@ -112,7 +112,7 @@
                     o1[0] = sigmoidf_(bf_lo(g.z)) * v1[0] + t1[0]; o1[1] = sigmoidf_(bf_hi(g.z)) * v1[1] + t1[1]; o1[2] = sigmoidf_(bf_lo(g.w)) * v1[2] + t1[2]; o1[3] = sigmoidf_(bf_hi(g.w)) * v1[3] + t1[3];
                     u32x4 w; w.x = cvt_pk_bf16(o0[0], o0[1]); w.y = cvt_pk_bf16(o0[2], o0[3]); w.z = cvt_pk_bf16(o1[0], o1[1]); w.w = cvt_pk_bf16(o1[2], o1[3]);
                     *(u32x4*)(op + bj * HALF) = w; }
-                if (m & 1) asm volatile("" ::: "memory"); }
+                asm volatile("" ::: "memory"); }
     }
 };
 struct EpiResid {
@@ -134,7 +134,7 @@
                     *(u32x4*)(op + bj * HALF) = w; }
                 q += __shfl_xor(q, 16); q += __shfl_xor(q, 32);
                 if (fq == 0) atomicAdd(ss + grow, q);
-                if (m & 1) asm volatile("" ::: "memory"); }
+                asm volatile("" ::: "memory"); }
     }
 };
 struct EpiUp {
@@ -171,7 +171,7 @@
 #pragma unroll
                 for (int bj = 0; bj < 2; ++bj) { const f32x4 x0 = *(const f32x4*)(hp + bj * HALF), x1 = *(const f32x4*)(hp + bj * HALF + 4);
                     *(f32x4*)(hp + bj * HALF) = acc[ai][bj][m][0] + x0; *(f32x4*)(hp + bj * HALF + 4) = acc[ai][bj][m][1] + x1; }
-                if (m & 1) asm volatile("" ::: "memory"); }
+                asm volatile("" ::: "memory"); }
     }
 };
 
@@ -465,46 +465,47 @@
     __syncthreads();
 }
 
-constexpr int SA_LDS_PER_WAVE = 4096;
-DI void sample_attn_task(LAS unsigned char* wlds, const bf16* proj, const float* cmk, const float* cmv, const float* cwk, const float* cwv, const float* sinks,
-                         bf16* atto, float* out_wk, float* out_wv, int b, int g, int lane) {
-    LAS float* qs = (LAS float*)wlds; LAS float* sc = (LAS float*)(wlds + 1024);
+constexpr int SA_HALF = 24576, SA_SC = 1024, SA_RED = 4096;
+DI void sample_attn_item(LAS unsigned char* lds, const bf16* proj, const float* cmk, const float* cmv, const float* cwk, const float* cwv, const float* sinks,
+                         bf16* atto, float* out_wk, float* out_wv, int b, int gp) {
+    const int tid = threadIdx.x, th = tid & 255, lane = tid & 63; const int half = __builtin_amdgcn_readfirstlane(tid >> 8);
+    const int g = 2 * gp + half;
+    LAS unsigned char* hl = lds + half * SA_HALF;
+    LAS float* qs = (LAS float*)hl; LAS float* sc = (LAS float*)(hl + SA_SC); LAS float* red = (LAS float*)(hl + SA_RED);
     const size_t row = (size_t)(ROW_SAMP + b);
-#pragma unroll
-    for (int hh = 0; hh < 4; ++hh) qs[hh * 64 + lane] = bf2f(proj[row * INW + C_Q + (4 * g + hh) * 64 + lane]);
-    asm volatile("s_waitcnt lgkmcnt(0)" ::: "memory");
-#pragma unroll 1
-    for (int rr = 0; rr < 3; ++rr) {
-        const int j = lane + 64 * rr;
-        float s0 = 0.f, s1 = 0.f, s2 = 0.f, s3 = 0.f;
-        if (j < 145) {
-            if (j < 144) {
-                const float* kp = (j < 16) ? cmk + ((size_t)(b * 16 + j) * 4 + g) * 64 : cwk + ((size_t)(b * 128 + (j - 16)) * 4 + g) * 64;
-                float* okp = (j >= 17) ? out_wk + ((size_t)(b * 128 + (j - 17)) * 4 + g) * 64 : nullptr;
-#pragma unroll 4
-                for (int d4 = 0; d4 < 16; ++d4) { const f32x4 kv = *((const f32x4*)kp + d4);
-                    if (okp) *((f32x4*)okp + d4) = kv;
-                    const f32x4 q0 = *(const LAS f32x4*)(qs + 0 * 64 + 4 * d4), q1 = *(const LAS f32x4*)(qs + 1 * 64 + 4 * d4), q2 = *(const LAS f32x4*)(qs + 2 * 64 + 4 * d4), q3 = *(const LAS f32x4*)(qs + 3 * 64 + 4 * d4);
-                    s0 += q0.x * kv.x + q0.y * kv.y + q0.z * kv.z + q0.w * kv.w; s1 += q1.x * kv.x + q1.y * kv.y + q1.z * kv.z + q1.w * kv.w;
-                    s2 += q2.x * kv.x + q2.y * kv.y + q2.z * kv.z + q2.w * kv.w; s3 += q3.x * kv.x + q3.y * kv.y + q3.z * kv.z + q3.w * kv.w; }
-            } else {
-                const bf16* kp = proj + row * INW + C_K + g * 64; float* okp = out_wk + ((size_t)(b * 128 + 127) * 4 + g) * 64;
-#pragma unroll 4
-                for (int d4 = 0; d4 < 16; ++d4) { const u32x2 w = *((const u32x2*)kp + d4); const f32x4 kv = (f32x4){bflo(w.x), bfhi(w.x), bflo(w.y), bfhi(w.y)};
-                    *((f32x4*)okp + d4) = kv;
-                    const f32x4 q0 = *(const LAS f32x4*)(qs + 0 * 64 + 4 * d4), q1 = *(const LAS f32x4*)(qs + 1 * 64 + 4 * d4), q2 = *(const LAS f32x4*)(qs + 2 * 64 + 4 * d4), q3 = *(const LAS f32x4*)(qs + 3 * 64 + 4 * d4);
-                    s0 += q0.x * kv.x + q0.y * kv.y + q0.z * kv.z + q0.w * kv.w; s1 += q1.x * kv.x + q1.y * kv.y + q1.z * kv.z + q1.w * kv.w;
-                    s2 += q2.x * kv.x + q2.y * kv.y + q2.z * kv.z + q2.w * kv.w; s3 += q3.x * kv.x + q3.y * kv.y + q3.z * kv.z + q3.w * kv.w; }
-            }
+    { const int hh = th >> 6, d = th & 63; qs[hh * 64 + d] = bf2f(proj[row * INW + C_Q + (4 * g + hh) * 64 + d]); }
+    __syncthreads();
+    const int d4 = th & 15, jg = th >> 4;
+    float sl[4];
+#pragma unroll
+    for (int hh = 0; hh < 4; ++hh) sl[hh] = __builtin_amdgcn_exp2f(-0.5f * (float)(4 * g + hh + 1));
+    {
+        f32x4 kv[9];
+#pragma unroll
+        for (int m = 0; m < 9; ++m) { const int j = jg + 16 * m;
+            const float* kp = (j < 16) ? cmk + ((size_t)(b * 16 + j) * 4 + g) * 64 : cwk + ((size_t)(b * 128 + (j - 16)) * 4 + g) * 64;
+            kv[m] = *((const f32x4*)kp + d4); }
+        f32x4 qv[4];
+#pragma unroll
+        for (int hh = 0; hh < 4; ++hh) qv[hh] = *(const LAS f32x4*)(qs + hh * 64 + 4 * d4);
+#pragma unroll
+        for (int m = 0; m < 9; ++m) { const int j = jg + 16 * m;
+            if (j >= 17) *((f32x4*)(out_wk + ((size_t)(b * 128 + (j - 17)) * 4 + g) * 64) + d4) = kv[m];
             const float dist = (j < 16) ? 0.f : (float)(144 - j);
-            const float b0 = __builtin_amdgcn_exp2f(-0.5f * (float)(4 * g + 1)), b1 = __builtin_amdgcn_exp2f(-0.5f * (float)(4 * g + 2)), b2 = __builtin_amdgcn_exp2f(-0.5f * (float)(4 * g + 3)), b3 = __builtin_amdgcn_exp2f(-0.5f * (float)(4 * g + 4));
-            sc[0 * 160 + j] = s0 * 0.125f - b0 * dist; sc[1 * 160 + j] = s1 * 0.125f - b1 * dist; sc[2 * 160 + j] = s2 * 0.125f - b2 * dist; sc[3 * 160 + j] = s3 * 0.125f - b3 * dist;
-        }
-    }
-    asm volatile("s_waitcnt lgkmcnt(0)" ::: "memory");
-#pragma unroll
-    for (int hh = 0; hh < 4; ++hh) {
-        const float sink = sinks[4 * g + hh];
+#pragma unroll
+            for (int hh = 0; hh < 4; ++hh) { float sdot = qv[hh].x * kv[m].x + qv[hh].y * kv[m].y + qv[hh].z * kv[m].z + qv[hh].w * kv[m].w;
+                sdot += __shfl_xor(sdot, 1); sdot += __shfl_xor(sdot, 2); sdot += __shfl_xor(sdot, 4); sdot += __shfl_xor(sdot, 8);
+                if (d4 == 0) sc[hh * 160 + j] = sdot * 0.125f - sl[hh] * dist; } }
+        const u32x2 w = *((const u32x2*)(proj + row * INW + C_K + g * 64) + d4); const f32x4 kn = (f32x4){bflo(w.x), bfhi(w.x), bflo(w.y), bfhi(w.y)};
+        if (th < 16) *((f32x4*)(out_wk + ((size_t)(b * 128 + 127) * 4 + g) * 64) + d4) = kn;
+#pragma unroll
+        for (int hh = 0; hh < 4; ++hh) { float sdot = qv[hh].x * kn.x + qv[hh].y * kn.y + qv[hh].z * kn.z + qv[hh].w * kn.w;
+            sdot += __shfl_xor(sdot, 1); sdot += __shfl_xor(sdot, 2); sdot += __shfl_xor(sdot, 4); sdot += __shfl_xor(sdot, 8);
+            if (th == 0) sc[hh * 160 + 144] = sdot * 0.125f; }
+    }
+    __syncthreads();
+    {
+        const int hh = th >> 6; const float sink = sinks[4 * g + hh];
         float v[3]; float mx = sink;
 #pragma unroll
         for (int rr = 0; rr < 3; ++rr) { const int j = lane + 64 * rr; v[rr] = (j < 145) ? sc[hh * 160 + j] : -1e30f; mx = fmaxf(mx, v[rr]); }
@@ -517,23 +518,33 @@
 #pragma unroll
         for (int rr = 0; rr < 3; ++rr) { const int j = lane + 64 * rr; if (j < 145) sc[hh * 160 + j] = v[rr] * inv; }
     }
-    asm volatile("s_waitcnt lgkmcnt(0)" ::: "memory");
-    float o0 = 0.f, o1 = 0.f, o2 = 0.f, o3 = 0.f;
-#pragma unroll 4
-    for (int j = 0; j < 144; ++j) {
-        const float* vp = (j < 16) ? cmv + ((size_t)(b * 16 + j) * 4 + g) * 64 : cwv + ((size_t)(b * 128 + (j - 16)) * 4 + g) * 64;
-        const float vv = vp[lane];
-        if (j >= 17) out_wv[((size_t)(b * 128 + (j - 17)) * 4 + g) * 64 + lane] = vv;
-        o0 += sc[0 * 160 + j] * vv; o1 += sc[1 * 160 + j] * vv; o2 += sc[2 * 160 + j] * vv; o3 += sc[3 * 160 + j] * vv;
-    }
-    { const float vv = bf2f(proj[row * INW + C_V + g * 64 + lane]);
-      out_wv[((size_t)(b * 128 + 127) * 4 + g) * 64 + lane] = vv;
-      o0 += sc[0 * 160 + 144] * vv; o1 += sc[1 * 160 + 144] * vv; o2 += sc[2 * 160 + 144] * vv; o3 += sc[3 * 160 + 144] * vv; }
-    bf16* op = atto + row * 1024 + (4 * g) * 64 + lane;
-    op[0] = (bf16)(pk2(o0, 0.f) & 0xffffu); op[64] = (bf16)(pk2(o1, 0.f) & 0xffffu); op[128] = (bf16)(pk2(o2, 0.f) & 0xffffu); op[192] = (bf16)(pk2(o3, 0.f) & 0xffffu);
-    asm volatile("s_waitcnt lgkmcnt(0)" ::: "memory");
-}
-
+    __syncthreads();
+    {
+        f32x4 vv[9];
+#pragma unroll
+        for (int m = 0; m < 9; ++m) { const int j = jg + 16 * m;
+            const float* vp = (j < 16) ? cmv + ((size_t)(b * 16 + j) * 4 + g) * 64 : cwv + ((size_t)(b * 128 + (j - 16)) * 4 + g) * 64;
+            vv[m] = *((const f32x4*)vp + d4); }
+        f32x4 o[4]; o[0] = o[1] = o[2] = o[3] = (f32x4){0.f, 0.f, 0.f, 0.f};
+#pragma unroll
+        for (int m = 0; m < 9; ++m) { const int j = jg + 16 * m;
+            if (j >= 17) *((f32x4*)(out_wv + ((size_t)(b * 128 + (j - 17)) * 4 + g) * 64) + d4) = vv[m];
+#pragma unroll
+            for (int hh = 0; hh < 4; ++hh) o[hh] += vv[m] * sc[hh * 160 + j]; }
+        if (th < 16) { const u32x2 w = *((const u32x2*)(proj + row * INW + C_V + g * 64) + d4); const f32x4 vn = (f32x4){bflo(w.x), bfhi(w.x), bflo(w.y), bfhi(w.y)};
+            *((f32x4*)(out_wv + ((size_t)(b * 128 + 127) * 4 + g) * 64) + d4) = vn;
+#pragma unroll
+            for (int hh = 0; hh < 4; ++hh) o[hh] += vn * sc[hh * 160 + 144]; }
+#pragma unroll
+        for (int hh = 0; hh < 4; ++hh) *(LAS f32x4*)(red + (jg * 16 + d4) * 16 + hh * 4) = o[hh];
+    }
+    __syncthreads();
+    { const int hh = th >> 6, d = th & 63; float acc = 0.f;
+#pragma unroll
+      for (int grp = 0; grp < 16; ++grp) acc += red[(grp * 16 + (d >> 2)) * 16 + hh * 4 + (d & 3)];
+      atto[row * 1024 + (4 * g + hh) * 64 + d] = (bf16)(pk2(acc, 0.f) & 0xffffu); }
+    __syncthreads();
+}
 
 constexpr int SK_KC = 512, SK_STRIDE = 1040, SK_BUF = 32 * SK_STRIDE;
 template <class F> DI void skinny_task(LAS unsigned char* lds, const bf16* A, int lda, const bf16* Wt, int ldw, int n0, int k0, int klen, F epi) {
@@ -577,50 +588,62 @@
 }
 
 constexpr int LRU_G = 0;
-constexpr int LRU_XCF = 65536;
-constexpr int LRU_XCB = 98304;
-constexpr int LRU_CARRY = 115712;
-constexpr int LRU_LDS = 119808;
+constexpr int LRU_XCB = 65536;
+constexpr int LRU_COMP = 82944;
+constexpr int LRU_CARRY = 87040;
+constexpr int LRU_CARRY2 = 96256;
+constexpr int LRU_LDS = 100352;
 struct LruP { const bf16* proj; const bf16* wg; const float* conv_w; const float* conv_b; const float* bgx; const float* bga; const float* aparam;
               const float* state_conv; const float* state_h; float* agg; bf16* lruo; float* out_hs; };
 template <int MODE>
 DI void lru_unit(LAS unsigned char* lds, const LruP& P, int seqc  , int n, const LAS float* carry) {
     const int tid = threadIdx.x, lane = tid & 63; const int wave = __builtin_amdgcn_readfirstlane(tid >> 6);
-    LAS float* G = (LAS float*)(lds + LRU_G); LAS float* XE = G; LAS float* XCF = (LAS float*)(lds + LRU_XCF);
+    typedef float f32x2v __attribute__((ext_vector_type(2)));
+    LAS float* G = (LAS float*)(lds + LRU_G); LAS float* XE = G; LAS f32x2v* COMP = (LAS f32x2v*)(lds + LRU_COMP);
     const int nrows = (MODE != 2 && seqc == 0) ? 16 : 64;
     const int row0 = (MODE == 2) ? ROW_SAMP + 64 * seqc : (seqc == 0 ? ROW_META : 64 * (seqc - 1));
-    const int ch = tid & 127, cg = n * 128 + ch;
+    const int ch = tid & 127, cg = n * 128 + ch; const int seg = __builtin_amdgcn_readfirstlane(tid >> 7);
+    const int r32 = lane & 31, hi = lane >> 5;
+    bf16x8 bw[8];
+    { const bf16* wp = P.wg + ((size_t)(n * 256 + 32 * wave + r32)) * 128 + 8 * hi;
+#pragma unroll
+      for (int ks = 0; ks < 8; ++ks) bw[ks] = *(const bf16x8*)(wp + 16 * ks); }
+    float yv[16];
+    if (MODE != 0) {
+#pragma unroll
+        for (int k = 0; k < 16; ++k) yv[k] = bf2f(P.proj[(size_t)(row0 + 16 * seg + k) * INW + C_YB + cg]); }
     if (MODE != 2) {
-        for (int i = tid; i < 67 * 128; i += 512) { const int e = i >> 7; int t = e - 3; float v = 0.f;
+        for (int i = tid; i < 67 * 16; i += 512) { const int e = i >> 4, c8 = (i & 15) * 8; const int t = e - 3; u32x4 v = (u32x4){0u, 0u, 0u, 0u};
             if (t < nrows) { int row = -1;
                 if (seqc == 0) { if (t >= 0) row = ROW_META + t; }
                 else { const int tokn = 64 * (seqc - 1) + t; row = (tokn >= 0) ? tokn : ROW_META + 16 + tokn; }
-                if (row >= 0) v = bf2f(P.proj[(size_t)row * INW + C_XB + n * 128 + (i & 127)]); }
-            XE[i] = v; }
+                if (row >= 0) v = *(const u32x4*)(P.proj + (size_t)row * INW + C_XB + n * 128 + c8); }
+            *(LAS f32x4*)(XE + e * 128 + c8) = (f32x4){bflo(v.x), bfhi(v.x), bflo(v.y), bfhi(v.y)};
+            *(LAS f32x4*)(XE + e * 128 + c8 + 4) = (f32x4){bflo(v.z), bfhi(v.z), bflo(v.w), bfhi(v.w)}; }
         __syncthreads();
     }
+    float xc[16];
     { const float w0 = P.conv_w[0 * LRUW + cg], w1 = P.conv_w[1 * LRUW + cg], w2 = P.conv_w[2 * LRUW + cg], w3 = P.conv_w[3 * LRUW + cg], cb = P.conv_b[cg];
-      float xc[16];
-#pragma unroll
-      for (int k = 0; k < 16; ++k) { const int t = (tid >> 7) + 4 * k;
-          if (MODE != 2) xc[k] = w0 * XE[(t + 0) * 128 + ch] + w1 * XE[(t + 1) * 128 + ch] + w2 * XE[(t + 2) * 128 + ch] + w3 * XE[(t + 3) * 128 + ch] + cb;
-          else { const int b = 64 * seqc + t; const float* scp = P.state_conv + (size_t)b * 3 * LRUW + cg;
-                 xc[k] = w0 * scp[0] + w1 * scp[LRUW] + w2 * scp[2 * LRUW] + w3 * bf2f(P.proj[(size_t)(row0 + t) * INW + C_XB + cg]) + cb; } }
-      if (MODE != 2) __syncthreads();
-#pragma unroll
-      for (int k = 0; k < 16; ++k) { const int t = (tid >> 7) + 4 * k; const float v = (t < nrows) ? xc[k] : 0.f; XCF[t * 128 + ch] = v;
-          *(LAS bf16*)(lds + LRU_XCB + t * 272 + ch * 2) = (bf16)(pk2(v, 0.f) & 0xffffu); } }
-    __syncthreads();
-    { const int r32 = lane & 31, hi = lane >> 5;
-      f32x16 acc0 = {}, acc1 = {};
-      const bf16* wp = P.wg + ((size_t)(n * 256 + 32 * wave + r32)) * 128 + 8 * hi;
+      if (MODE != 2) {
+          float x0 = XE[(16 * seg + 0) * 128 + ch], x1 = XE[(16 * seg + 1) * 128 + ch], x2 = XE[(16 * seg + 2) * 128 + ch];
+#pragma unroll
+          for (int k = 0; k < 16; ++k) { const float x3 = XE[(16 * seg + k + 3) * 128 + ch]; xc[k] = w0 * x0 + w1 * x1 + w2 * x2 + w3 * x3 + cb; x0 = x1; x1 = x2; x2 = x3; }
+      } else {
+#pragma unroll
+          for (int k = 0; k < 16; ++k) { const int t = 16 * seg + k; const int b = 64 * seqc + t; const float* scp = P.state_conv + (size_t)b * 3 * LRUW + cg;
+              xc[k] = w0 * scp[0] + w1 * scp[LRUW] + w2 * scp[2 * LRUW] + w3 * bf2f(P.proj[(size_t)(row0 + t) * INW + C_XB + cg]) + cb; }
+      }
+#pragma unroll
+      for (int k = 0; k < 16; ++k) { const int t = 16 * seg + k; if (t >= nrows) xc[k] = 0.f;
+          *(LAS bf16*)(lds + LRU_XCB + t * 272 + ch * 2) = (bf16)(pk2(xc[k], 0.f) & 0xffffu); } }
+    __syncthreads();
+    { f32x16 acc0 = {}, acc1 = {};
 #pragma unroll
       for (int ks = 0; ks < 8; ++ks) {
-          const bf16x8 bw = *(const bf16x8*)(wp + 16 * ks);
           const bf16x8 a0 = *(const LAS bf16x8*)(lds + LRU_XCB + r32 * 272 + (16 * ks + 8 * hi) * 2);
           const bf16x8 a1 = *(const LAS bf16x8*)(lds + LRU_XCB + (r32 + 32) * 272 + (16 * ks + 8 * hi) * 2);
-          acc0 = __builtin_amdgcn_mfma_f32_32x32x16_bf16(a0, bw, acc0, 0, 0, 0);
-          acc1 = __builtin_amdgcn_mfma_f32_32x32x16_bf16(a1, bw, acc1, 0, 0, 0);
+          acc0 = __builtin_amdgcn_mfma_f32_32x32x16_bf16(a0, bw[ks], acc0, 0, 0, 0);
+          acc1 = __builtin_amdgcn_mfma_f32_32x32x16_bf16(a1, bw[ks], acc1, 0, 0, 0);
       }
       const int col = 32 * wave + r32;
       const float bias = (wave < 4) ? P.bgx[n * 128 + col] : P.bga[n * 128 + col - 128];
@@ -628,39 +651,40 @@
       for (int r = 0; r < 16; ++r) { const int t = crow(r, hi); G[t * 256 + col] = sigm(acc0[r] + bias); G[(t + 32) * 256 + col] = sigm(acc1[r] + bias); }
     }
     __syncthreads();
+    float av[16], bv[16];
     { const float ap = P.aparam[cg]; const float ex = __expf(-ap);
       const float sp = (ex < 0.03f) ? ex * (1.0f - ex * (0.5f - ex * (0.333333333f - ex * (0.25f - ex * 0.2f)))) : logf(1.0f + ex);
 #pragma unroll
-      for (int k = 0; k < 16; ++k) { const int t = (tid >> 7) + 4 * k;
-          const float gx = G[t * 256 + ch], ga = G[t * 256 + 128 + ch], xc = XCF[t * 128 + ch];
-          const float loga = -8.0f * ga * sp; const float a = __builtin_amdgcn_exp2f(LOG2E * loga); const float bb = sqrtf(neg_expm1(2.0f * loga)) * gx * xc;
-          G[t * 256 + ch] = a; G[t * 256 + 128 + ch] = bb; } }
+      for (int k = 0; k < 16; ++k) { const int t = 16 * seg + k;
+          const float gx = G[t * 256 + ch], ga = G[t * 256 + 128 + ch];
+          const float loga = -8.0f * ga * sp; av[k] = __builtin_amdgcn_exp2f(LOG2E * loga); bv[k] = sqrtf(neg_expm1(2.0f * loga)) * gx * xc[k];
+          if (MODE != 2 && t >= nrows) { av[k] = 1.f; bv[k] = 0.f; } } }
+    if (MODE == 2) {
+#pragma unroll
+        for (int k = 0; k < 16; ++k) { const int t = 16 * seg + k; const int b = 64 * seqc + t;
+            const float h = av[k] * P.state_h[(size_t)b * LRUW + cg] + bv[k]; P.out_hs[(size_t)b * LRUW + cg] = h;
+            P.lruo[(size_t)(row0 + t) * 1024 + cg] = (bf16)(pk2(gelu_tanh(yv[k]) * h, 0.f) & 0xffffu); }
+        __syncthreads();
+        return;
+    }
+    { float p = 1.f, h = 0.f;
+#pragma unroll
+      for (int k = 0; k < 16; ++k) { h = av[k] * h + bv[k]; p *= av[k]; }
+      COMP[seg * 128 + ch] = (f32x2v){p, h}; }
     __syncthreads();
     if (MODE == 0) {
-        if (tid < 128) { float h = 0.f, p = 1.f;
-            for (int t = 0; t < nrows; ++t) { const float a = G[t * 256 + ch], bb = G[t * 256 + 128 + ch]; h = a * h + bb; p *= a; }
+        if (seg == 3) { float p = 1.f, h = 0.f;
+#pragma unroll
+            for (int sI = 0; sI < 4; ++sI) { const f32x2v c = COMP[sI * 128 + ch]; h = c.x * h + c.y; p *= c.x; }
             P.agg[((size_t)seqc * 2 + 0) * LRUW + cg] = p; P.agg[((size_t)seqc * 2 + 1) * LRUW + cg] = h; }
-    } else if (MODE == 1) {
-        if (tid < 128) { float h = carry[ch];
-            for (int t = 0; t < 64; ++t) { const float a = G[t * 256 + ch], bb = G[t * 256 + 128 + ch]; h = a * h + bb; G[t * 256 + ch] = h; } }
-        __syncthreads();
     } else {
-#pragma unroll
-        for (int k = 0; k < 16; ++k) { const int t = (tid >> 7) + 4 * k; const int b = 64 * seqc + t;
-            const float h = G[t * 256 + ch] * P.state_h[(size_t)b * LRUW + cg] + G[t * 256 + 128 + ch]; G[t * 256 + ch] = h; P.out_hs[(size_t)b * LRUW + cg] = h; }
-        __syncthreads();
-    }
-    if (MODE != 0) {
-        for (int i = tid; i < 64 * 16; i += 512) { const int t = i >> 4, c8 = (i & 15) * 8; const size_t row = (size_t)(row0 + t);
-            const u32x4 y = *(const u32x4*)(P.proj + row * INW + C_YB + n * 128 + c8);
-            const f32x4 h0 = *(const LAS f32x4*)(G + t * 256 + c8), h1 = *(const LAS f32x4*)(G + t * 256 + c8 + 4);
-            u32x4 w; w.x = pk2(gelu_tanh(bflo(y.x)) * h0.x, gelu_tanh(bfhi(y.x)) * h0.y); w.y = pk2(gelu_tanh(bflo(y.y)) * h0.z, gelu_tanh(bfhi(y.y)) * h0.w);
-            w.z = pk2(gelu_tanh(bflo(y.z)) * h1.x, gelu_tanh(bfhi(y.z)) * h1.y); w.w = pk2(gelu_tanh(bflo(y.w)) * h1.z, gelu_tanh(bfhi(y.w)) * h1.w);
-            *(u32x4*)(P.lruo + row * 1024 + n * 128 + c8) = w; }
-    }
-    __syncthreads();
-}
-
+        float h = carry[ch];
+        for (int sI = 0; sI < seg; ++sI) { const f32x2v c = COMP[sI * 128 + ch]; h = c.x * h + c.y; }
+#pragma unroll
+        for (int k = 0; k < 16; ++k) { h = av[k] * h + bv[k];
+            P.lruo[(size_t)(row0 + 16 * seg + k) * 1024 + cg] = (bf16)(pk2(gelu_tanh(yv[k]) * h, 0.f) & 0xffffu); }
+    }
+}
 
 #define RLX_AGENT __ATOMIC_RELAXED, __HIP_MEMORY_SCOPE_AGENT
 #define XB_TMO      128
@@ -727,6 +751,8 @@
 constexpr size_t WS_CTL = 0, CTL_ZERO_BYTES = 65536;
 constexpr int CW_BAR = 4096;
 
+typedef const Args __attribute__((address_space(4)))* KArgs;
+#define KA() ({ KArgs p_ = (KArgs)__builtin_amdgcn_kernarg_segment_ptr(); asm volatile("" : "+s"(p_)); p_; })
 __global__ void __launch_bounds__(NWAVES * 64, 2) griffin_fwd(Args args) {
     extern __shared__ __attribute__((aligned(16))) unsigned char lds_raw[];
     LAS unsigned char* lds = (LAS unsigned char*)lds_raw;
@@ -735,10 +761,10 @@
 #define bx ((int)blockIdx.x)
 #define gw (bx * NWAVES + wave)
 #define NGW (G * NWAVES)
-#define ws (args.ws)
-#define out (args.out)
-#define x_prompt (args.in[0])
-#define x_sample (args.in[1])
+#define ws (ka->ws)
+#define out (ka->out)
+#define x_prompt (ka->in[0])
+#define x_sample (ka->in[1])
 #define Wo_t ((bf16*)(ws + WS_WO))
 #define Wup_t ((bf16*)(ws + WS_WUP))
 #define Wdn_t ((bf16*)(ws + WS_WDN))
@@ -759,11 +785,14 @@
 #define AGG ((float*)(ws + WS_AGG))
 #define SS ((float*)(ws + WS_SS))
 #define PART ((float*)(ws + WS_C))
-    const int lo = args.ph_lo, hi_ph = args.ph_hi;
+    int lo, hi_ph; { const KArgs ka = KA(); lo = ka->ph_lo; hi_ph = ka->ph_hi; }
 #if MK_N_LAUNCHES == 1 && !defined(ALL_CG_SYNC)
     if (tid < 32) ((LAS unsigned*)(lds + MISC_OFF))[tid] = 0u;
     __syncthreads();
-    const XcdBarrier xbar = xcd_barrier_post((unsigned*)(ws + WS_CTL) + CW_BAR, (volatile LAS unsigned*)(lds + MISC_OFF) + 8);
+    XcdBarrier xbar; { const KArgs ka = KA(); xbar = xcd_barrier_post((unsigned*)(ws + WS_CTL) + CW_BAR, (volatile LAS unsigned*)(lds + MISC_OFF) + 8); }
+#endif
+#ifndef DUP_PHASE
+#define DUP_PHASE -1
 #endif
 #ifndef P2_PARTS
 #define P2_PARTS 31
@@ -783,29 +812,31 @@
 #endif
 
     if (IN(0)) {
+        const KArgs ka = KA();
         LAS float* scr = (LAS float*)(lds + wave * 16384);
         constexpr int I_IN = 32 * 240, I_O = 32 * 64, I_UP = 32 * 256, I_DN = 128 * 64, I_L = 16 * 64, I_G = 128;
         constexpr int NITEMS = I_IN + I_O + I_UP + I_DN + 2 * I_L + I_G;
         for (int it = gw; it < NITEMS; it += NGW) {
             int r = it;
-            if (r < I_IN) { p0_transpose_item(args.in[10], DM, INW, Win_t, 0, nullptr, scr, r, lane); continue; } r -= I_IN;
-            if (r < I_O) { p0_transpose_item(args.in[21], DM, DM, Wo_t, 0, nullptr, scr, r, lane); continue; } r -= I_O;
-            if (r < I_UP) { p0_transpose_item(args.in[23], DM, DFF, Wup_t, 0, args.in[22], scr, r, lane); continue; } r -= I_UP;
-            if (r < I_DN) { p0_transpose_item(args.in[24], DFF, DM, Wdn_t, 0, nullptr, scr, r, lane); continue; } r -= I_DN;
-            if (r < I_L) { p0_transpose_item(args.in[19], LRUW, DM, Wlru_t, 0, nullptr, scr, r, lane); continue; } r -= I_L;
-            if (r < I_L) { p0_transpose_item(args.in[20], LRUW, DM, Watt_t, 0, nullptr, scr, r, lane); continue; } r -= I_L;
+            if (r < I_IN) { p0_transpose_item(ka->in[10], DM, INW, Win_t, 0, nullptr, scr, r, lane); continue; } r -= I_IN;
+            if (r < I_O) { p0_transpose_item(ka->in[21], DM, DM, Wo_t, 0, nullptr, scr, r, lane); continue; } r -= I_O;
+            if (r < I_UP) { p0_transpose_item(ka->in[23], DM, DFF, Wup_t, 0, ka->in[22], scr, r, lane); continue; } r -= I_UP;
+            if (r < I_DN) { p0_transpose_item(ka->in[24], DFF, DM, Wdn_t, 0, nullptr, scr, r, lane); continue; } r -= I_DN;
+            if (r < I_L) { p0_transpose_item(ka->in[19], LRUW, DM, Wlru_t, 0, nullptr, scr, r, lane); continue; } r -= I_L;
+            if (r < I_L) { p0_transpose_item(ka->in[20], LRUW, DM, Watt_t, 0, nullptr, scr, r, lane); continue; } r -= I_L;
             { const int nb = r >> 4, which = (r >> 3) & 1, sub = r & 7;
-              p0_transpose_item((which ? args.in[15] : args.in[13]) + (size_t)nb * 128 * 128, 128, 128, Wg_t + (size_t)nb * 256 * 128, which * 128, nullptr, scr, sub, lane); }
+              p0_transpose_item((which ? ka->in[15] : ka->in[13]) + (size_t)nb * 128 * 128, 128, 128, Wg_t + (size_t)nb * 256 * 128, which * 128, nullptr, scr, sub, lane); }
         }
         for (int m = gw; m < MROWS; m += NGW) {
-            const float* xr = (m < TX) ? x_prompt + (size_t)m * DM : (m < ROW_META) ? x_sample + (size_t)(m - ROW_SAMP) * DM : (m < ROW_PAD) ? args.in[8] + (size_t)(m - ROW_META) * DM : nullptr;
-            p0_norm_row(xr, args.in[9], XN + (size_t)m * DM, (m >= TX) ? XTAIL + (size_t)(m - TX) * DM : nullptr, lane);
+            const float* xr = (m < TX) ? x_prompt + (size_t)m * DM : (m < ROW_META) ? x_sample + (size_t)(m - ROW_SAMP) * DM : (m < ROW_PAD) ? ka->in[8] + (size_t)(m - ROW_META) * DM : nullptr;
+            p0_norm_row(xr, ka->in[9], XN + (size_t)m * DM, (m >= TX) ? XTAIL + (size_t)(m - TX) * DM : nullptr, lane);
         }
         for (int i = bx * 512 + tid; i < MROWS; i += G * 512) SS[i] = 0.f;
     }
     GRID_BAR(0);
 
     if (IN(1)) {
+        const KArgs ka = KA();
         pg8::Gemm g{XN, Win_t, MROWS, INW, DM};
         pg8::ProjOrder S; S.init(MROWS, INW, G, bx); S.n1 = MROWS / 256; S.vtile = C_V / 256;
         pg8::EpiProj E{PROJ, INW, VT, MROWS};
@@ -814,32 +845,49 @@
     GRID_BAR(1);
 
     if (IN(2)) {
-        if (P2_PARTS & 1) for (int u = bx; u < 512; u += G) attn_unit(lds, PROJ, VT, ATTO, args.in[18], u >> 2, u & 3);
-        LruP LP{PROJ, Wg_t, args.in[11], args.in[12], args.in[14], args.in[16], args.in[17], args.in[6], args.in[7], AGG, LRUO, out + O_HS};
+        const KArgs ka = KA();
+        if (P2_PARTS & 1) for (int u = bx; u < 512; u += G) attn_unit(lds, PROJ, VT, ATTO, ka->in[18], u >> 2, u & 3);
+        LruP LP{PROJ, Wg_t, ka->in[11], ka->in[12], ka->in[14], ka->in[16], ka->in[17], ka->in[6], ka->in[7], AGG, LRUO, out + O_HS};
         if (P2_PARTS & 2) for (int u = bx; u < NCHUNK_SEQ * 8; u += G) lru_unit<0>(lds, LP, u >> 3, u & 7, nullptr);
-        if (P2_PARTS & 4) for (int u = bx; u < 16; u += G) lru_unit<2>(lds, LP, u >> 3, u & 7, nullptr);
-        if ((P2_PARTS & 8) && gw < 512) sample_attn_task(lds + wave * SA_LDS_PER_WAVE, PROJ, args.in[2], args.in[3], args.in[4], args.in[5], args.in[18], ATTO, out + O_WKS, out + O_WVS, gw >> 2, gw & 3, lane);
+        if (P2_PARTS & 4) { const int u = bx - (G - 16); if (u >= 0) lru_unit<2>(lds, LP, u >> 3, u & 7, nullptr); }
+        if (P2_PARTS & 8) for (int u = bx; u < 256; u += G) sample_attn_item(lds, PROJ, ka->in[2], ka->in[3], ka->in[4], ka->in[5], ka->in[18], ATTO, out + O_WKS, out + O_WVS, u >> 1, u & 1);
         const int gt = bx * 512 + tid, NT = G * 512;
         for (int i = gt; i < 16 * 256; i += NT) { const int r = i >> 8, c = i & 255; out[O_MK + i] = bf2f(PROJ[(size_t)(ROW_META + r) * INW + C_K + c]); out[O_MV + i] = bf2f(PROJ[(size_t)(ROW_META + r) * INW + C_V + c]); }
         for (int i = gt; i < 128 * 256; i += NT) { const int r = i >> 8, c = i & 255; out[O_WK + i] = bf2f(PROJ[(size_t)(TX - 128 + r) * INW + C_K + c]); out[O_WV + i] = bf2f(PROJ[(size_t)(TX - 128 + r) * INW + C_V + c]); }
         for (int i = gt; i < 3 * 1024; i += NT) { const int r = i >> 10, c = i & 1023; out[O_CONV + i] = bf2f(PROJ[(size_t)(TX - 3 + r) * INW + C_XB + c]); }
         for (int i = gt; i < 128 * 3 * 1024; i += NT) { const int b = i / 3072, r = (i / 1024) % 3, c = i & 1023;
-            out[O_CONVS + i] = (r < 2) ? args.in[6][((size_t)b * 3 + r + 1) * LRUW + c] : bf2f(PROJ[(size_t)(ROW_SAMP + b) * INW + C_XB + c]); }
+            out[O_CONVS + i] = (r < 2) ? ka->in[6][((size_t)b * 3 + r + 1) * LRUW + c] : bf2f(PROJ[(size_t)(ROW_SAMP + b) * INW + C_XB + c]); }
         for (int i = gt; i < 128 * 128; i += NT) { const int row = ROW_META + (i >> 7), c8 = (i & 127) * 8;
             *(u32x4*)(ATTO + (size_t)row * 1024 + c8) = (u32x4){0u, 0u, 0u, 0u}; *(u32x4*)(LRUO + (size_t)row * 1024 + c8) = (u32x4){0u, 0u, 0u, 0u}; }
     }
     GRID_BAR(2);
 
     if (IN(3)) {
-        LruP LP{PROJ, Wg_t, args.in[11], args.in[12], args.in[14], args.in[16], args.in[17], args.in[6], args.in[7], AGG, LRUO, out + O_HS};
+        const KArgs ka = KA();
+        LruP LP{PROJ, Wg_t, ka->in[11], ka->in[12], ka->in[14], ka->in[16], ka->in[17], ka->in[6], ka->in[7], AGG, LRUO, out + O_HS};
         const int n = bx & 7, cb = bx >> 3, cstep = G >> 3;
-        LAS float* carry = (LAS float*)(lds + LRU_CARRY);
-        if (tid < 128) { float h = 0.f; int nextc = cb, slot = 0;
-            for (int k = 0; k < NCHUNK_SEQ; ++k) {
-                if (k == nextc + 1) { if (slot < 8) carry[slot * 128 + tid] = h; ++slot; nextc += cstep; }
-                const float a = AGG[((size_t)k * 2 + 0) * LRUW + n * 128 + tid], bb = AGG[((size_t)k * 2 + 1) * LRUW + n * 128 + tid]; h = a * h + bb; }
-            if (cb == 0) out[O_H + n * 128 + tid] = h; }
-        __syncthreads();
+        LAS float* carry = (LAS float*)(lds + LRU_CARRY2);
+        {
+            typedef float f32x2v __attribute__((ext_vector_type(2)));
+            LAS f32x2v* RC = (LAS f32x2v*)(lds + LRU_CARRY);
+            for (int task = tid; task < 9 * 128; task += 512) { const int rj = task >> 7, chn = task & 127;
+                const int k0 = (rj == 0) ? 0 : cb + 1 + cstep * (rj - 1), k1 = (rj == 8) ? NCHUNK_SEQ : cb + 1 + cstep * rj;
+                float p = 1.f, h = 0.f; const float* ap = AGG + (size_t)k0 * 2 * LRUW + n * 128 + chn;
+                int k = k0;
+                for (; k + 8 <= k1; k += 8) { float a8[8], b8[8];
+#pragma unroll
+                    for (int q = 0; q < 8; ++q) { a8[q] = ap[(size_t)(2 * q) * LRUW]; b8[q] = ap[(size_t)(2 * q + 1) * LRUW]; }
+#pragma unroll
+                    for (int q = 0; q < 8; ++q) { h = a8[q] * h + b8[q]; p *= a8[q]; }
+                    ap += 16 * LRUW; }
+                for (; k < k1; ++k) { const float a1 = ap[0], b1 = ap[LRUW]; h = a1 * h + b1; p *= a1; ap += 2 * LRUW; }
+                RC[rj * 128 + chn] = (f32x2v){p, h}; }
+            __syncthreads();
+            if (tid < 128) { float h = 0.f;
+#pragma unroll
+                for (int rj = 0; rj < 9; ++rj) { const f32x2v c = RC[rj * 128 + tid]; h = c.x * h + c.y; if (rj < 8) carry[rj * 128 + tid] = h; }
+                if (cb == 0) out[O_H + n * 128 + tid] = h; }
+        }
         { int slot = 0; for (int c = cb; c < 256; c += cstep, ++slot) lru_unit<1>(lds, LP, c + 1, n, carry + slot * 128); }
         for (int t = bx; t < 64; t += G)
             skinny_task(lds, ATTO + (size_t)ROW_SAMP * 1024, 1024, Watt_t, 1024, 32 * t, 0, 1024, [&](int row, int col, float v) {
@@ -851,6 +899,7 @@
     GRID_BAR(3);
 
     if (IN(4)) {
+        const KArgs ka = KA();
         for (int t = bx; t < 64; t += G)
             skinny_task(lds, LRUO + (size_t)ROW_SAMP * 1024, 1024, Wlru_t, 1024, 32 * t, 0, 1024, [&](int row, int col, float v) {
                 const float o = sigm(bf2f(PROJ[(size_t)(ROW_SAMP + row) * INW + C_GL + col])) * v + TAILF[(size_t)row * DM + col];
@@ -862,6 +911,7 @@
     GRID_BAR(4);
 
     if (IN(5)) {
+        const KArgs ka = KA();
         for (int t = bx; t < 64; t += G)
             skinny_task(lds, MERGED + (size_t)ROW_SAMP * DM, DM, Wo_t, DM, 32 * t, 0, DM, [&](int row, int col, float v) {
                 const float h = XTAIL[(size_t)row * DM + col] + v;
@@ -875,6 +925,7 @@
     GRID_BAR(5);
 
     if (IN(6)) {
+        const KArgs ka = KA();
         for (int t = bx; t < 256; t += G)
             skinny_task(lds, HB + (size_t)ROW_SAMP * DM, DM, Wup_t, DM, 32 * t, 0, DM, [&](int row, int col, float v) {
                 const float a = fmaxf(v * __builtin_amdgcn_rsqf(SS[ROW_SAMP + row] * (1.0f / DM) + RMS_EPS), 0.f);
@@ -886,17 +937,22 @@
     GRID_BAR(6);
 
     if (IN(7)) {
+        const KArgs ka = KA();
         for (int t = bx; t < 256; t += G) { const int ksp = t >> 6;
             skinny_task(lds, UB + (size_t)ROW_SAMP * DFF, DFF, Wdn_t, DFF, 32 * (t & 63), 2048 * ksp, 2048, [&](int row, int col, float v) {
                 PART[((size_t)ksp * 128 + row) * DM + col] = v; }); }
         pg8::Gemm g{UB, Wdn_t, TX, DM, DFF}; pg8::StaticOrder S; S.init(TX, DM, G, bx);
-        pg8::EpiDown E{pg8::BigBuf{out + O_Y, TAILF}};
-        pg8::gemm_phase<pg8::EpiDown, pg8::StaticOrder, true, true>(lds, g, S, E);
+#if DUP_PHASE == 7
+        if (lo == 0) { pg8::EpiProj E0{HB, DM, HB, DM}; pg8::gemm_phase<pg8::EpiProj, pg8::StaticOrder, true, true>(lds, g, S, E0); } else
+#endif
+        { pg8::EpiDown E{pg8::BigBuf{out + O_Y, TAILF}};
+        pg8::gemm_phase<pg8::EpiDown, pg8::StaticOrder, true, true>(lds, g, S, E); }
     }
     GRID_BAR(7);
 
     if (IN(8)) {
-        const float* gf = args.in[25];
+        const KArgs ka = KA();
+        const float* gf = ka->in[25];
         for (int m = gw; m < TX + NSAMP; m += NGW) {
             const bool smp = (m >= TX);
             const float* src = smp ? TAILF + (size_t)(m - TX) * DM : out + O_Y + (size_t)m * DM;
@@ -941,11 +997,18 @@
     for (int i = 0; i < 26; ++i) a.in[i] = (const float*)d_in[i];
     a.out = (float*)d_out; a.ws = (unsigned char*)d_ws;
     if (MK_N_LAUNCHES == 1) {
-        a.ph_lo = 0; a.ph_hi = N_PHASES;
-        if (hipMemsetAsync((char*)d_ws + WS_CTL, 0, CTL_ZERO_BYTES, stream) != hipSuccess) { fprintf(stderr, "kernel_launch: hipMemsetAsync failed\n"); return; }
-        void* kargs[] = {&a};
-        hipError_t e = hipLaunchCooperativeKernel((const void*)griffin_fwd, dim3(grid), dim3(NWAVES * 64), kargs, LDS_BYTES, stream);
-        if (e != hipSuccess) fprintf(stderr, "kernel_launch: cooperative launch failed: %s (grid %d)\n", hipGetErrorString(e), grid);
+        const int ncut = (DUP_PHASE >= 0) ? 2 : 1;
+        const int kd = DUP_PHASE % 100;
+        for (int li = 0; li < ncut; ++li) {
+            if (ncut == 1) { a.ph_lo = 0; a.ph_hi = N_PHASES; }
+            else if (li == 0) { a.ph_lo = 0; a.ph_hi = kd + 1; }
+            else { a.ph_lo = (DUP_PHASE >= 100) ? kd + 1 : kd; a.ph_hi = N_PHASES; }
+            if (hipMemsetAsync((char*)d_ws + WS_CTL, 0, CTL_ZERO_BYTES, stream) != hipSuccess) { fprintf(stderr, "kernel_launch: hipMemsetAsync failed\n"); return; }
+            if (li == 1 && DUP_PHASE == 5) (void)hipMemsetAsync((char*)d_ws + WS_SS, 0, (size_t)MROWS * 4, stream);
+            void* kargs[] = {&a};
+            hipError_t e = hipLaunchCooperativeKernel((const void*)griffin_fwd, dim3(grid), dim3(NWAVES * 64), kargs, LDS_BYTES, stream);
+            if (e != hipSuccess) fprintf(stderr, "kernel_launch: cooperative launch failed: %s (grid %d)\n", hipGetErrorString(e), grid);
+        }
     } else {
         for (int p = 0; p < N_PHASES; ++p) { a.ph_lo = p; a.ph_hi = p + 1; hipLaunchKernelGGL(griffin_fwd, dim3(grid), dim3(NWAVES * 64), LDS_BYTES, stream, a); }
     }
```
